# Kernel tuning notes

Hardware: AMD Instinct MI355X
Metric: run time of the kernel (lower is better)

The kernel has to match this reference:

```python
"""One layer of a bidirectional hybrid diffusion / flow-matching backbone over latent tokens.

Two parallel token-mixer branches (bidirectional gated DeltaNet, bidirectional Mamba-2 SSD) run on the
same adaLN-modulated RMSNormed input, sharing ONE combined input projection. Each branch is projected to
D_MODEL, the branches are merged with per-channel sigmoid gates (Griffin-style), followed by one output
projection. A SwiGLU FFN follows. The context sequence is an un-noised prefix of the trunk: it uses the
same weights, is modulated by c_ctx, reads only itself, and hands its final scan states (per direction)
to the latent scans.

Inputs : x (BATCH, SEQ, D_MODEL), c (BATCH, D_MODEL), ctx (BATCH, CTX_LEN, D_MODEL), c_ctx (D_MODEL,),
         plus per-layer parameters stacked along a leading DEPTH axis.
Output : latent stream (BATCH, SEQ, D_MODEL) after the final RMSNorm.
"""
import math
import numpy as np
import jax
import jax.numpy as jnp
from jax import lax

D_MODEL = 1024
BATCH = 4
SEQ = 8192
DEPTH = 1

CTX_LEN = 256
GRID_W = 64
EPS = 1e-6
CONV_K = 3
CHUNK = 64
N_DIR = 2
N_BRANCH = 2
GDN_HEADS = 8
GDN_DK = 128
GDN_DV = 128
GDN_QK = GDN_HEADS * GDN_DK
GDN_WIDTH = GDN_HEADS * GDN_DV
SSM_INNER = 2 * D_MODEL
SSM_HEAD_DIM = 64
SSM_HEADS = SSM_INNER // SSM_HEAD_DIM
SSM_GROUPS = 4
SSM_STATE = 128
SSM_XBC = SSM_INNER + 2 * SSM_GROUPS * SSM_STATE
D_FF = ((8 * D_MODEL // 3 + 255) // 256) * 256
IN_SIZES = (
    2 * GDN_QK + GDN_WIDTH,
    GDN_WIDTH,
    N_DIR * GDN_HEADS,
    N_DIR * GDN_HEADS,
    SSM_INNER,
    SSM_XBC,
    N_DIR * SSM_HEADS,
    N_BRANCH * D_MODEL,
)
D_IN_PROJ = sum(IN_SIZES)


def _split_cols(t, sizes):
    idx = np.cumsum(np.array(sizes))[:-1].tolist()
    return jnp.split(t, idx, axis=-1)


def _rmsnorm(x, w):
    x32 = x.astype(jnp.float32)
    y = x32 * lax.rsqrt(jnp.mean(x32 * x32, axis=-1, keepdims=True) + EPS)
    return y.astype(x.dtype) * w


def _l2norm(x):
    x32 = x.astype(jnp.float32)
    return (x32 * lax.rsqrt(jnp.sum(x32 * x32, axis=-1, keepdims=True) + EPS)).astype(x.dtype)


def _flip(t):
    return jnp.flip(t, axis=1)


def _dwconv_centred(u, w, b):
    pad = CONV_K // 2
    length = u.shape[-2]
    up = jnp.pad(u, [(0, 0)] * (u.ndim - 2) + [(pad, pad), (0, 0)])
    out = b
    for j in range(CONV_K):
        out = out + up[..., j:j + length, :] * w[j]
    return out


def _short_conv(u, w, b, latent):
    if latent:
        bsz, length, ch = u.shape
        rows = length // GRID_W
        return _dwconv_centred(u.reshape(bsz, rows, GRID_W, ch), w, b).reshape(bsz, length, ch)
    return _dwconv_centred(u, w, b)


def _to_chunks(t):
    bsz, length = t.shape[:2]
    return jnp.moveaxis(t.reshape(bsz, length // CHUNK, CHUNK, *t.shape[2:]), 1, 0)


def _from_chunks(t):
    t = jnp.moveaxis(t, 0, 1)
    return t.reshape(t.shape[0], t.shape[1] * t.shape[2], *t.shape[3:])


def _gdn_chunked(q, k, v, g, beta, s0):
    """Chunked gated delta rule. q,k (B,L,H,DK), v (B,L,H,DV), g log-decay (B,L,H), beta (B,L,H),
    s0 (B,H,DK,DV). S_t = a_t (I - b_t k_t k_t^T) S_{t-1} + b_t k_t v_t^T ;  o_t = S_t^T q_t."""
    out_dtype = v.dtype
    q, k, v, g, beta = (t.astype(jnp.float32) for t in (q, k, v, g, beta))
    idx = jnp.arange(CHUNK)
    incl = idx[:, None] >= idx[None, :]
    strict = idx[:, None] > idx[None, :]
    eye = jnp.eye(CHUNK, dtype=jnp.float32)

    def step(s, inp):
        qc, kc, vc, gc, bc = inp
        qh, kh, vh = (jnp.swapaxes(t, 1, 2) for t in (qc, kc, vc))
        gcum = jnp.cumsum(jnp.swapaxes(gc, 1, 2), axis=-1)
        bh = jnp.swapaxes(bc, 1, 2)[..., None]
        decay = jnp.exp(jnp.where(incl, gcum[..., :, None] - gcum[..., None, :], -jnp.inf))
        kb = kh * bh
        lower = jnp.where(strict, jnp.einsum('bhid,bhjd->bhij', kb, kh) * decay, 0.0) + eye
        rhs = jnp.concatenate([kb * jnp.exp(gcum)[..., None], vh * bh], axis=-1)
        sol = lax.linalg.triangular_solve(lower, rhs, left_side=True, lower=True, unit_diagonal=True)
        w_c, u_c = sol[..., :GDN_DK], sol[..., GDN_DK:]
        v_new = u_c - jnp.einsum('bhck,bhkv->bhcv', w_c, s)
        attn = jnp.einsum('bhik,bhjk->bhij', qh, kh) * decay
        o = (jnp.einsum('bhck,bhkv->bhcv', qh * jnp.exp(gcum)[..., None], s)
             + jnp.einsum('bhij,bhjv->bhiv', attn, v_new))
        g_last = gcum[..., -1:]
        s = (s * jnp.exp(g_last)[..., None]
             + jnp.einsum('bhck,bhcv->bhkv', kh * jnp.exp(g_last - gcum)[..., None], v_new))
        return s, jnp.swapaxes(o, 1, 2)

    s_fin, o = lax.scan(step, s0, tuple(_to_chunks(t) for t in (q, k, v, g, beta)))
    return _from_chunks(o).astype(out_dtype), s_fin


def _ssd_chunked(x, dt, a, bm, cm, h0):
    """Chunked Mamba-2 SSD with grouped B/C. x (B,L,H,P), dt (B,L,H), a (H,) negative,
    bm, cm (B,L,G,N), h0 (B,H,P,N).  h_t = exp(dt_t a) h_{t-1} + dt_t x_t B_t^T ;  y_t = h_t C_t."""
    out_dtype = x.dtype
    x, dt, bm, cm = (t.astype(jnp.float32) for t in (x, dt, bm, cm))
    bsz = x.shape[0]
    rep = SSM_HEADS // SSM_GROUPS
    idx = jnp.arange(CHUNK)
    incl = idx[:, None] >= idx[None, :]

    def step(h, inp):
        xc, dtc, bc, cc = inp
        acum = jnp.cumsum(jnp.swapaxes(dtc * a, 1, 2), axis=-1).reshape(bsz, SSM_GROUPS, rep, CHUNK)
        seg = jnp.exp(jnp.where(incl, acum[..., :, None] - acum[..., None, :], -jnp.inf))
        xdt = (xc * dtc[..., None]).reshape(bsz, CHUNK, SSM_GROUPS, rep, SSM_HEAD_DIM)
        cb = jnp.einsum('bign,bjgn->bgij', cc, bc)
        y_diag = jnp.einsum('bgij,bgrij,bjgrp->bigrp', cb, seg, xdt)
        hg = h.reshape(bsz, SSM_GROUPS, rep, SSM_HEAD_DIM, SSM_STATE)
        y_off = jnp.einsum('bign,bgrpn,bgri->bigrp', cc, hg, jnp.exp(acum))
        a_last = acum[..., -1:]
        new = jnp.einsum('bjgn,bgrj,bjgrp->bgrpn', bc, jnp.exp(a_last - acum), xdt)
        hg = hg * jnp.exp(a_last)[..., None] + new
        y = (y_diag + y_off).reshape(bsz, CHUNK, SSM_HEADS, SSM_HEAD_DIM)
        return hg.reshape(h.shape), y

    h_fin, y = lax.scan(step, h0, tuple(_to_chunks(t) for t in (x, dt, bm, cm)))
    return _from_chunks(y).astype(out_dtype), h_fin


def _gdn_bidir(q, k, v, g, beta, s_f, s_b):
    o_f, s_f = _gdn_chunked(q, k, v, g[:, :, 0], beta[:, :, 0], s_f)
    o_b, s_b = _gdn_chunked(_flip(q), _flip(k), _flip(v), _flip(g[:, :, 1]), _flip(beta[:, :, 1]), s_b)
    return o_f + _flip(o_b), s_f, s_b


def _ssd_bidir(xs, dt, a_log, bm, cm, h_f, h_b):
    a = -jnp.exp(a_log.astype(jnp.float32))
    y_f, h_f = _ssd_chunked(xs, dt[:, :, 0], a[0], bm, cm, h_f)
    y_b, h_b = _ssd_chunked(_flip(xs), _flip(dt[:, :, 1]), a[1], _flip(bm), _flip(cm), h_b)
    return y_f + _flip(y_b), h_f, h_b


def _mixer_inputs(h, latent, w_in, gdn_conv_w, gdn_conv_b, gdn_a_log, gdn_dt_bias,
                  ssm_conv_w, ssm_conv_b, ssm_dt_bias):
    bsz, length, _ = h.shape
    qkv, z_gdn, a_gdn, b_gdn, z_ssm, xbc, dt_raw, br_gate = _split_cols(h @ w_in, IN_SIZES)
    qkv = jax.nn.silu(_short_conv(qkv, gdn_conv_w, gdn_conv_b, latent))
    q, k, v = _split_cols(qkv, (GDN_QK, GDN_QK, GDN_WIDTH))
    q = _l2norm(q.reshape(bsz, length, GDN_HEADS, GDN_DK)) * GDN_DK ** -0.5
    k = _l2norm(k.reshape(bsz, length, GDN_HEADS, GDN_DK))
    v = v.reshape(bsz, length, GDN_HEADS, GDN_DV)
    g = -jnp.exp(gdn_a_log) * jax.nn.softplus(a_gdn.reshape(bsz, length, N_DIR, GDN_HEADS) + gdn_dt_bias)
    beta = jax.nn.sigmoid(b_gdn.reshape(bsz, length, N_DIR, GDN_HEADS))
    xbc = jax.nn.silu(_short_conv(xbc, ssm_conv_w, ssm_conv_b, latent))
    xs, bm, cm = _split_cols(xbc, (SSM_INNER, SSM_GROUPS * SSM_STATE, SSM_GROUPS * SSM_STATE))
    xs = xs.reshape(bsz, length, SSM_HEADS, SSM_HEAD_DIM)
    bm = bm.reshape(bsz, length, SSM_GROUPS, SSM_STATE)
    cm = cm.reshape(bsz, length, SSM_GROUPS, SSM_STATE)
    dt = jax.nn.softplus(dt_raw.reshape(bsz, length, N_DIR, SSM_HEADS) + ssm_dt_bias)
    return q, k, v, g, beta, z_gdn, xs, bm, cm, dt, z_ssm, br_gate


def _mixer_output(o_gdn, z_gdn, y_ssm, xs, z_ssm, br_gate, gdn_norm_w, ssm_d, ssm_norm_w,
                  w_br_gdn, w_br_ssm, w_out):
    bsz, length = o_gdn.shape[:2]
    o = _rmsnorm(o_gdn, gdn_norm_w) * jax.nn.silu(z_gdn.reshape(bsz, length, GDN_HEADS, GDN_DV))
    p_gdn = o.reshape(bsz, length, GDN_WIDTH) @ w_br_gdn
    y = (y_ssm + ssm_d[:, None] * xs).reshape(bsz, length, SSM_INNER) * jax.nn.silu(z_ssm)
    y = _rmsnorm(y.reshape(bsz, length, SSM_GROUPS, SSM_INNER // SSM_GROUPS),
                 ssm_norm_w.reshape(SSM_GROUPS, SSM_INNER // SSM_GROUPS)).reshape(bsz, length, SSM_INNER)
    p_ssm = y @ w_br_ssm
    gate_gdn, gate_ssm = jnp.split(br_gate, N_BRANCH, axis=-1)
    merged = jax.nn.sigmoid(gate_gdn) * p_gdn + jax.nn.sigmoid(gate_ssm) * p_ssm
    return merged @ w_out


def _swiglu(h, w_ffn_in, w_ffn_out):
    gate, up = jnp.split(h @ w_ffn_in, 2, axis=-1)
    return (jax.nn.silu(gate) * up) @ w_ffn_out


def setup_inputs(seed: int = 0) -> dict:
    key = jax.random.key(seed)
    ks = jax.random.split(key, 26)

    def nrm(i, shape, scale):
        return scale * jax.random.normal(ks[i], shape, jnp.float32)

    def gain(i, shape):
        return 1.0 + 0.02 * jax.random.normal(ks[i], shape, jnp.float32)

    def a_log(i, shape):
        return jnp.log(jax.random.uniform(ks[i], shape, jnp.float32, 1.0, 16.0))

    def dt_bias(i, shape):
        dt = jnp.exp(jax.random.uniform(ks[i], shape, jnp.float32, math.log(1e-3), math.log(1e-1)))
        return dt + jnp.log(-jnp.expm1(-dt))

    return {
        "x": nrm(0, (BATCH, SEQ, D_MODEL), 1.0),
        "c": nrm(1, (BATCH, D_MODEL), 1.0),
        "ctx": nrm(2, (BATCH, CTX_LEN, D_MODEL), 1.0),
        "c_ctx": nrm(3, (D_MODEL,), 1.0),
        "ada_w": nrm(4, (DEPTH, D_MODEL, 6 * D_MODEL), 0.5 * D_MODEL ** -0.5),
        "ada_b": nrm(5, (DEPTH, 6 * D_MODEL), 0.01),
        "norm1_w": gain(6, (DEPTH, D_MODEL)),
        "w_in": nrm(7, (DEPTH, D_MODEL, D_IN_PROJ), D_MODEL ** -0.5),
        "gdn_conv_w": nrm(8, (DEPTH, CONV_K, 2 * GDN_QK + GDN_WIDTH), CONV_K ** -0.5),
        "gdn_conv_b": nrm(9, (DEPTH, 2 * GDN_QK + GDN_WIDTH), 0.01),
        "gdn_a_log": a_log(10, (DEPTH, N_DIR, GDN_HEADS)),
        "gdn_dt_bias": dt_bias(11, (DEPTH, N_DIR, GDN_HEADS)),
        "gdn_norm_w": gain(12, (DEPTH, GDN_DV)),
        "ssm_conv_w": nrm(13, (DEPTH, CONV_K, SSM_XBC), CONV_K ** -0.5),
        "ssm_conv_b": nrm(14, (DEPTH, SSM_XBC), 0.01),
        "ssm_a_log": a_log(15, (DEPTH, N_DIR, SSM_HEADS)),
        "ssm_dt_bias": dt_bias(16, (DEPTH, N_DIR, SSM_HEADS)),
        "ssm_d": gain(17, (DEPTH, SSM_HEADS)),
        "ssm_norm_w": gain(18, (DEPTH, SSM_INNER)),
        "w_br_gdn": nrm(19, (DEPTH, GDN_WIDTH, D_MODEL), GDN_WIDTH ** -0.5),
        "w_br_ssm": nrm(20, (DEPTH, SSM_INNER, D_MODEL), SSM_INNER ** -0.5),
        "w_out": nrm(21, (DEPTH, D_MODEL, D_MODEL), D_MODEL ** -0.5),
        "norm2_w": gain(22, (DEPTH, D_MODEL)),
        "w_ffn_in": nrm(23, (DEPTH, D_MODEL, 2 * D_FF), D_MODEL ** -0.5),
        "w_ffn_out": nrm(24, (DEPTH, D_FF, D_MODEL), D_FF ** -0.5),
        "norm_f_w": gain(25, (D_MODEL,)),
    }


def reference(x, c, ctx, c_ctx, ada_w, ada_b, norm1_w, w_in, gdn_conv_w, gdn_conv_b, gdn_a_log,
              gdn_dt_bias, gdn_norm_w, ssm_conv_w, ssm_conv_b, ssm_a_log, ssm_dt_bias, ssm_d,
              ssm_norm_w, w_br_gdn, w_br_ssm, w_out, norm2_w, w_ffn_in, w_ffn_out, norm_f_w):
    bsz = x.shape[0]
    silu_c = jax.nn.silu(c)[:, None, :]
    silu_cc = jax.nn.silu(c_ctx)
    h_lat, h_ctx = x, ctx
    for i in range(DEPTH):
        sh1, sc1, g1, sh2, sc2, g2 = jnp.split(silu_c @ ada_w[i] + ada_b[i], 6, axis=-1)
        csh1, csc1, cg1, csh2, csc2, cg2 = jnp.split(silu_cc @ ada_w[i] + ada_b[i], 6, axis=-1)
        prm = (w_in[i], gdn_conv_w[i], gdn_conv_b[i], gdn_a_log[i], gdn_dt_bias[i],
               ssm_conv_w[i], ssm_conv_b[i], ssm_dt_bias[i])
        a_lat = _rmsnorm(h_lat, norm1_w[i]) * (1 + sc1) + sh1
        a_ctx = _rmsnorm(h_ctx, norm1_w[i]) * (1 + csc1) + csh1
        (cq, ck, cv, cgd, cbeta, cz_gdn, cxs, cbm, ccm, cdt, cz_ssm, cgate) = _mixer_inputs(a_ctx, False, *prm)
        (lq, lk, lv, lgd, lbeta, lz_gdn, lxs, lbm, lcm, ldt, lz_ssm, lgate) = _mixer_inputs(a_lat, True, *prm)
        s0 = jnp.zeros((bsz, GDN_HEADS, GDN_DK, GDN_DV), jnp.float32)
        h0 = jnp.zeros((bsz, SSM_HEADS, SSM_HEAD_DIM, SSM_STATE), jnp.float32)
        co_gdn, s_f, s_b = _gdn_bidir(cq, ck, cv, cgd, cbeta, s0, s0)
        lo_gdn, _, _ = _gdn_bidir(lq, lk, lv, lgd, lbeta, s_f, s_b)
        cy_ssm, hf, hb = _ssd_bidir(cxs, cdt, ssm_a_log[i], cbm, ccm, h0, h0)
        ly_ssm, _, _ = _ssd_bidir(lxs, ldt, ssm_a_log[i], lbm, lcm, hf, hb)
        out_prm = (gdn_norm_w[i], ssm_d[i], ssm_norm_w[i], w_br_gdn[i], w_br_ssm[i], w_out[i])
        h_lat = h_lat + g1 * _mixer_output(lo_gdn, lz_gdn, ly_ssm, lxs, lz_ssm, lgate, *out_prm)
        f_lat = _rmsnorm(h_lat, norm2_w[i]) * (1 + sc2) + sh2
        h_lat = h_lat + g2 * _swiglu(f_lat, w_ffn_in[i], w_ffn_out[i])
        if i < DEPTH - 1:
            h_ctx = h_ctx + cg1 * _mixer_output(co_gdn, cz_gdn, cy_ssm, cxs, cz_ssm, cgate, *out_prm)
            f_ctx = _rmsnorm(h_ctx, norm2_w[i]) * (1 + csc2) + csh2
            h_ctx = h_ctx + cg2 * _swiglu(f_ctx, w_ffn_in[i], w_ffn_out[i])
    return _rmsnorm(h_lat, norm_f_w)
```

## Files before the change

kernel.hip:

```cpp
#include <hip/hip_runtime.h>
#include <hip/hip_cooperative_groups.h>
#include <cstdio>
#include <cstdint>
namespace cg = cooperative_groups;


#ifndef MK_PER_PHASE
#define MK_PER_PHASE 0
#endif

#define LAS __attribute__((address_space(3)))
typedef unsigned short bf16_t;
typedef short bf16x8 __attribute__((ext_vector_type(8)));
typedef short bf16x4 __attribute__((ext_vector_type(4)));
typedef float f32x4 __attribute__((ext_vector_type(4)));
typedef float f32x2 __attribute__((ext_vector_type(2)));
typedef unsigned u32x4 __attribute__((ext_vector_type(4)));
typedef unsigned u32x2 __attribute__((ext_vector_type(2)));

constexpr int NB = 4, SEQ = 8192, DM = 1024, CTXL = 256;
constexpr int M_LAT = NB * SEQ, M_CTX = NB * CTXL, M_ALL = M_LAT + M_CTX;
constexpr int NCH_LAT = M_LAT / 64, NCH = M_ALL / 64;
constexpr int D_IN = 11360, N1A = 3328, N1B = 3072, NZ = 5120, DFF = 2816, NF1 = 2 * DFF;
constexpr int QKV_LD = 3072, XBC_LD = 3072, SMALL_LD = 96;
constexpr float EPS = 1e-6f;

constexpr size_t MiB = 1u << 20;
constexpr size_t WS_CTL = 0;
constexpr size_t WS_MOD = 1 * MiB;
constexpr size_t WS_PAR = 1 * MiB + 512 * 1024;
constexpr size_t WS_OST = 2 * MiB;
constexpr size_t WS_RAT = 12 * MiB;
constexpr size_t WS_OST_UNUSED = 0;
constexpr size_t WS_PS = 3 * MiB;
constexpr size_t WS_GC = 3 * MiB;
constexpr size_t WS_W1A = 14 * MiB;
constexpr size_t WS_W1B = WS_W1A + (size_t)N1A * 1024 * 2;
constexpr size_t WS_WZ = WS_W1B + (size_t)N1B * 1024 * 2;
constexpr size_t WS_WBG = WS_WZ + (size_t)NZ * 1024 * 2;
constexpr size_t WS_WBS = WS_WBG + (size_t)1024 * 1024 * 2;
constexpr size_t WS_WO = WS_WBS + (size_t)1024 * 2048 * 2;
constexpr size_t WS_WF1 = WS_WO + (size_t)1024 * 1024 * 2;
constexpr size_t WS_WF2 = WS_WF1 + (size_t)NF1 * 1024 * 2;
constexpr size_t WS_WEND = WS_WF2 + (size_t)1024 * DFF * 2;
static_assert(WS_WEND <= 61 * MiB, "weights");
constexpr size_t WS_SMALL = 61 * MiB;
constexpr size_t WS_A = 74 * MiB;
constexpr size_t WS_BIG = 140 * MiB;
constexpr size_t WS_QKV = WS_BIG;
constexpr size_t WS_XBC = WS_BIG;
constexpr size_t WS_TA = 338 * MiB;
constexpr size_t WS_Y = 384 * MiB;
constexpr size_t WS_GATES = 140 * MiB;
constexpr size_t WS_M1 = 268 * MiB;
constexpr size_t WS_P = 140 * MiB;
constexpr size_t WS_H1 = 204 * MiB;
constexpr size_t WS_F = 268 * MiB;
constexpr size_t WS_ACT = 336 * MiB;
constexpr size_t WS_END = 512 * MiB;

constexpr int LDS_BYTES = 160 * 1024;
constexpr int RING_BYTES = 131072;
constexpr int XL_OFF = RING_BYTES;

typedef __bf16 bf16x2_t __attribute__((ext_vector_type(2)));
__device__ __forceinline__ unsigned cvt_pk_bf16(float lo, float hi) { const f32x2 v = {lo, hi}; const bf16x2_t b = __builtin_convertvector(v, bf16x2_t); return __builtin_bit_cast(unsigned, b); }
__device__ __forceinline__ float bf2f(unsigned short h) { return __uint_as_float((unsigned)h << 16); }
__device__ __forceinline__ float bflo(unsigned w) { return __uint_as_float(w << 16); }
__device__ __forceinline__ float bfhi(unsigned w) { return __uint_as_float(w & 0xffff0000u); }
__device__ __forceinline__ bf16_t f2bf(float f) { return (bf16_t)(cvt_pk_bf16(f, 0.f) & 0xffffu); }
__device__ __forceinline__ float sigmoidf_(float x) { return __builtin_amdgcn_rcpf(1.f + __expf(-x)); }
__device__ __forceinline__ float siluf_(float x) { return x * __builtin_amdgcn_rcpf(1.f + __expf(-x)); }
__device__ __forceinline__ float softplusf_(float x) { return fmaxf(x, 0.f) + log1pf(expf(-fabsf(x))); }
__device__ __forceinline__ float wave_sum(float v) {
#pragma unroll
    for (int o = 1; o < 64; o <<= 1) v += __shfl_xor(v, o);
    return v;
}
__device__ __forceinline__ void unpack8(u32x4 w, float (&f)[8]) { f[0] = bflo(w.x); f[1] = bfhi(w.x); f[2] = bflo(w.y); f[3] = bfhi(w.y); f[4] = bflo(w.z); f[5] = bfhi(w.z); f[6] = bflo(w.w); f[7] = bfhi(w.w); }
__device__ __forceinline__ u32x4 pack8(const float (&f)[8]) { u32x4 w; w.x = cvt_pk_bf16(f[0], f[1]); w.y = cvt_pk_bf16(f[2], f[3]); w.z = cvt_pk_bf16(f[4], f[5]); w.w = cvt_pk_bf16(f[6], f[7]); return w; }

namespace pg8 {
#define PG8_LAS __attribute__((address_space(3)))
constexpr int BM = 256, BK = 64, HALF = 128, HTB = HALF * BK * 2  , STAGE_BYTES = 8 * HTB, NXCD = 8, WGM = 8;
__host__ __device__ __forceinline__ int lds_byte(int r, int c) { const int st = (r >> 4) * 2 + (c >> 5), rr = r & 15, cc = c & 31, ob = rr * 64 + cc * 2; return st * 1024 + (ob ^ (((ob >> 9) & 1) << 5)); }
__host__ __device__ __forceinline__ void stage_rc(int b, int& R, int& C) { const int st = b / 1024, sb = b % 1024, swz = sb ^ (((sb >> 9) & 1) << 5); R = (st >> 1) * 16 + swz / 64; C = (st & 1) * 32 + (swz % 64) / 2; }
__host__ __device__ __forceinline__ int perm32(int rho) { const int n = rho >> 4, i = rho & 15; return 8 * (i >> 2) + 4 * n + (i & 3); }
struct Unit { int pm, pn; };
struct Gemm { const bf16_t* A; const bf16_t* Bt; int M, N, K; };
struct StaticOrder {
    int nM, nN, nwg, G, c;
    __host__ __device__ void init(int M, int N, int G_, int c_) { nM = M / BM; nN = N / BM; nwg = nM * nN; G = G_; c = c_; }
    __host__ __device__ bool next(int i, Unit& u) const {
        const long L = (long)i * G + c; if (L >= nwg) return false;
        int wgid = (int)L; { const int q = nwg / NXCD, r = nwg % NXCD, xcd = wgid % NXCD, off = wgid / NXCD; wgid = (xcd < r ? xcd * (q + 1) : r * (q + 1) + (xcd - r) * q) + off; }
        const int nig = WGM * nN, gid = wgid / nig, fm = gid * WGM, gsz = (nM - fm) < WGM ? (nM - fm) : WGM;
        u.pm = fm + ((wgid % nig) % gsz); u.pn = (wgid % nig) / gsz; return true;
    }
    __device__ __forceinline__ void a_ready(const Unit&) const {}
    __device__ __forceinline__ void done(const Unit&) const {}
};
template <class Epi, class Sched, bool ALIGN_EPI = false, bool SP2 = false>
__device__ __forceinline__ void gemm_phase(PG8_LAS unsigned char* lds, const Gemm g, const Sched& S, const Epi& E) {
    const int tid = threadIdx.x, wid = __builtin_amdgcn_readfirstlane(tid >> 6), lane = tid & 63, wr = wid >> 2, wc = wid & 3, fr = lane & 15, fq = lane >> 4;
    const int K = g.K, nt = K / BK;
    unsigned voffA[2], voffB[2];
#pragma unroll
    for (int i = 0; i < 2; ++i) { int R, C; stage_rc(tid * 16 + i * 8192, R, C); const int Rb = Epi::PERM ? ((R & ~31) + perm32(R & 31)) : R;
        voffA[i] = (unsigned)(R * K + C) * 2u; voffB[i] = (unsigned)(Rb * K + C) * 2u; }
    const size_t kstep = (size_t)(BK * 2);
    const size_t hstep = (size_t)HALF * K * 2;
    const size_t tstep = 2 * hstep;
    const unsigned ldsw = (unsigned)wid * 1024u;
    const int aoff = lds_byte(wr * 64 + fr, fq * 8), boff = lds_byte(wc * 32 + fr, fq * 8);
#define PG8_SA(b, h) (((b) * 2 + (h)) * HTB)
#define PG8_SB(b, h) ((4 + (b) * 2 + (h)) * HTB)
#define PG8_STAGE(bufoff, gbase, voff) do { _Pragma("unroll") for (int _i = 0; _i < 2; ++_i) \
        __builtin_amdgcn_global_load_lds((const unsigned*)((const char*)(gbase) + (voff)[_i]), (PG8_LAS unsigned*)(lds + (bufoff) + ldsw + _i * 8192), 16, 0, 0); } while (0)
#define PG8_LDA(dst, b, h) do { _Pragma("unroll") for (int m = 0; m < 4; ++m) _Pragma("unroll") for (int k = 0; k < 2; ++k) dst[m][k] = *(const PG8_LAS bf16x8*)(lds + PG8_SA(b, h) + aoff + m * 2048 + k * 1024); } while (0)
#define PG8_LDB(dst, b, h) do { _Pragma("unroll") for (int n = 0; n < 2; ++n) _Pragma("unroll") for (int k = 0; k < 2; ++k) dst[n][k] = *(const PG8_LAS bf16x8*)(lds + PG8_SB(b, h) + boff + n * 2048 + k * 1024); } while (0)
#define PG8_MMA(ai, bj, At, Bt) do { __builtin_amdgcn_s_setprio(1); _Pragma("unroll") for (int m = 0; m < 4; ++m) _Pragma("unroll") for (int n = 0; n < 2; ++n) _Pragma("unroll") for (int k = 0; k < 2; ++k) \
        acc[ai][bj][m][n] = __builtin_amdgcn_mfma_f32_16x16x32_bf16(Bt[n][k], At[m][k], acc[ai][bj][m][n], 0, 0, 0); __builtin_amdgcn_s_setprio(0); } while (0)
#define PG8_WAIT_V(n) asm volatile("s_waitcnt vmcnt(" #n ")" ::: "memory")
#define PG8_WAIT_L(n) asm volatile("s_waitcnt lgkmcnt(" #n ")" ::: "memory")
#define PG8_BAR __builtin_amdgcn_s_barrier()
#define PG8_SCHED __builtin_amdgcn_sched_barrier(0)
    Unit cur, nxt; int ui = 0;
    if (!S.next(0, cur)) return;
#ifdef PG8_STAGGER
    { const int g_ = (blockIdx.x >> 3) & 3; for (int i_ = 0; i_ < g_ * PG8_STAGGER; ++i_) __builtin_amdgcn_s_sleep(127); }
#endif
    f32x4 acc[2][2][4][2];
#pragma unroll
    for (int a = 0; a < 2; ++a)
#pragma unroll
        for (int b = 0; b < 2; ++b)
#pragma unroll
            for (int m = 0; m < 4; ++m)
#pragma unroll
                for (int n = 0; n < 2; ++n) acc[a][b][m][n] = (f32x4){0.f, 0.f, 0.f, 0.f};
    bf16x8 At[4][2], B0[2][2], B1[2][2];
    const char* cA = (const char*)g.A + (size_t)cur.pm * tstep; const char* cB = (const char*)g.Bt + (size_t)cur.pn * tstep;
    S.a_ready(cur);
    if constexpr (SP2) {
        PG8_STAGE(PG8_SB(0, 0), cB, voffB); PG8_STAGE(PG8_SB(0, 1), cB + hstep, voffB); PG8_STAGE(PG8_SA(0, 0), cA, voffA); PG8_STAGE(PG8_SA(0, 1), cA + hstep, voffA);
        if (wr == 1) PG8_BAR;
        PG8_WAIT_V(2); PG8_BAR;
        PG8_STAGE(PG8_SB(1, 0), cB + kstep, voffB); PG8_STAGE(PG8_SA(1, 0), cA + kstep, voffA); PG8_STAGE(PG8_SB(1, 1), cB + hstep + kstep, voffB);
        PG8_WAIT_V(6); PG8_BAR;
    } else {
        PG8_STAGE(PG8_SB(0, 0), cB, voffB); PG8_STAGE(PG8_SA(0, 0), cA, voffA); PG8_STAGE(PG8_SB(0, 1), cB + hstep, voffB); PG8_STAGE(PG8_SA(0, 1), cA + hstep, voffA);
        if (wr == 1) PG8_BAR;
        PG8_WAIT_V(4); PG8_BAR;
        PG8_STAGE(PG8_SB(1, 0), cB + kstep, voffB); PG8_STAGE(PG8_SA(1, 0), cA + kstep, voffA); PG8_STAGE(PG8_SB(1, 1), cB + hstep + kstep, voffB);
        PG8_WAIT_V(6); PG8_BAR;
    }
    for (;;) {
        const bool has_next = S.next(ui + 1, nxt);
        const char* nA = has_next ? (const char*)g.A + (size_t)nxt.pm * tstep : cA; const char* nB = has_next ? (const char*)g.Bt + (size_t)nxt.pn * tstep : cB;
        for (int t = 0; t < nt; t += 2) {
            const bool last = (t == nt - 2);
            const char* a1 = cA + (size_t)(t + 1) * kstep;
            const char* a2 = last ? nA : cA + (size_t)(t + 2) * kstep; const char* b2 = last ? nB : cB + (size_t)(t + 2) * kstep;
            const char* a3 = a2 + kstep; const char* b3 = b2 + kstep;
            if (last && has_next) S.a_ready(nxt);
            if constexpr (Epi::KSCALE) { if (t == 8 || t == 16 || t == 24) E.kscale(acc, cur, t >> 3, wr, fr); }
            if constexpr (SP2) {
            PG8_LDB(B0, 0, 0); PG8_LDB(B1, 0, 1); PG8_SCHED; PG8_LDA(At, 0, 0); PG8_STAGE(PG8_SA(1, 1), a1 + hstep, voffA);
            PG8_WAIT_V(8); PG8_WAIT_L(0); PG8_BAR; PG8_MMA(0, 0, At, B0); PG8_MMA(0, 1, At, B1); PG8_BAR; PG8_SCHED;
            PG8_LDA(At, 0, 1); PG8_STAGE(PG8_SB(0, 0), b2, voffB); PG8_STAGE(PG8_SB(0, 1), b2 + hstep, voffB); PG8_STAGE(PG8_SA(0, 0), a2, voffA);
            PG8_WAIT_V(8); PG8_WAIT_L(0); PG8_BAR; PG8_MMA(1, 0, At, B0); PG8_MMA(1, 1, At, B1); PG8_BAR; PG8_SCHED;
            PG8_LDB(B0, 1, 0); PG8_LDB(B1, 1, 1); PG8_SCHED; PG8_LDA(At, 1, 0); PG8_STAGE(PG8_SA(0, 1), a2 + hstep, voffA);
            PG8_WAIT_V(8); PG8_WAIT_L(0); PG8_BAR; PG8_MMA(0, 0, At, B0); PG8_MMA(0, 1, At, B1); PG8_BAR; PG8_SCHED;
            PG8_LDA(At, 1, 1); PG8_STAGE(PG8_SB(1, 0), b3, voffB); PG8_STAGE(PG8_SB(1, 1), b3 + hstep, voffB); PG8_STAGE(PG8_SA(1, 0), a3, voffA);
            PG8_WAIT_V(8); PG8_WAIT_L(0); PG8_BAR; PG8_MMA(1, 0, At, B0); PG8_MMA(1, 1, At, B1); PG8_BAR; PG8_SCHED;
            } else {
            PG8_LDB(B0, 0, 0); PG8_SCHED; PG8_LDA(At, 0, 0); PG8_STAGE(PG8_SA(1, 1), a1 + hstep, voffA);
            PG8_WAIT_L(8); PG8_BAR; PG8_WAIT_L(0); PG8_MMA(0, 0, At, B0); PG8_BAR; PG8_SCHED;
            PG8_LDB(B1, 0, 1); PG8_STAGE(PG8_SB(0, 0), b2, voffB);
            PG8_BAR; PG8_WAIT_L(0); PG8_MMA(0, 1, At, B1); PG8_BAR;
            PG8_LDA(At, 0, 1); PG8_STAGE(PG8_SA(0, 0), a2, voffA);
            PG8_BAR; PG8_WAIT_L(0); PG8_MMA(1, 0, At, B0); PG8_BAR; PG8_SCHED;
            PG8_STAGE(PG8_SB(0, 1), b2 + hstep, voffB);
            PG8_WAIT_V(6); PG8_BAR; PG8_MMA(1, 1, At, B1); PG8_BAR;
            PG8_LDB(B0, 1, 0); PG8_SCHED; PG8_LDA(At, 1, 0); PG8_STAGE(PG8_SA(0, 1), a2 + hstep, voffA);
            PG8_WAIT_L(8); PG8_BAR; PG8_WAIT_L(0); PG8_MMA(0, 0, At, B0); PG8_BAR; PG8_SCHED;
            PG8_LDB(B1, 1, 1); PG8_STAGE(PG8_SB(1, 0), b3, voffB);
            PG8_BAR; PG8_WAIT_L(0); PG8_MMA(0, 1, At, B1); PG8_BAR;
            PG8_LDA(At, 1, 1); PG8_STAGE(PG8_SA(1, 0), a3, voffA);
            PG8_BAR; PG8_WAIT_L(0); PG8_MMA(1, 0, At, B0); PG8_BAR; PG8_SCHED;
            PG8_STAGE(PG8_SB(1, 1), b3 + hstep, voffB);
            PG8_WAIT_V(6); PG8_BAR; PG8_MMA(1, 1, At, B1); PG8_BAR;
            }
        }
        if constexpr (ALIGN_EPI) { if (wr == 0) PG8_BAR; }
        if constexpr (!Epi::AFTER_DRAIN) { E(acc, cur, wr, wc, fr, fq); S.done(cur); }
        if (!has_next) break;
#pragma unroll
        for (int a = 0; a < 2; ++a)
#pragma unroll
            for (int b = 0; b < 2; ++b)
#pragma unroll
                for (int m = 0; m < 4; ++m)
#pragma unroll
                    for (int n = 0; n < 2; ++n) acc[a][b][m][n] = (f32x4){0.f, 0.f, 0.f, 0.f};
        cur = nxt; cA = nA; cB = nB; ++ui;
        if constexpr (ALIGN_EPI) { if (wr == 1) PG8_BAR; }
    }
    PG8_WAIT_V(0);
    if constexpr (!ALIGN_EPI) { if (wr == 0) PG8_BAR; }
    PG8_BAR;
    if constexpr (Epi::AFTER_DRAIN) { E.fused(acc, cur, wr, wc, fr, fq, lds, wid, lane); S.done(cur); }
#undef PG8_SA
#undef PG8_SB
#undef PG8_STAGE
#undef PG8_LDA
#undef PG8_LDB
#undef PG8_MMA
#undef PG8_WAIT_V
#undef PG8_WAIT_L
#undef PG8_BAR
#undef PG8_SCHED
}
}

using pg8::Unit; using pg8::HALF; using pg8::BM;
#define ACC_T const f32x4 (&acc)[2][2][4][2]
#define EPI_FOR_AI_M _Pragma("unroll") for (int ai = 0; ai < 2; ++ai) _Pragma("unroll") for (int m = 0; m < 4; ++m)
__device__ __forceinline__ void acc8(ACC_T, int ai, int bj, int m, float (&v)[8]) {
    const f32x4 a = acc[ai][bj][m][0], b = acc[ai][bj][m][1];
    v[0] = a[0]; v[1] = a[1]; v[2] = a[2]; v[3] = a[3]; v[4] = b[0]; v[5] = b[1]; v[6] = b[2]; v[7] = b[3];
}
__device__ __forceinline__ void ld8f(const float* p, float (&v)[8]) { const f32x4 a = *(const f32x4*)p, b = *(const f32x4*)(p + 4); v[0] = a[0]; v[1] = a[1]; v[2] = a[2]; v[3] = a[3]; v[4] = b[0]; v[5] = b[1]; v[6] = b[2]; v[7] = b[3]; }
__device__ __forceinline__ void st8f(float* p, const float (&v)[8]) { *(f32x4*)p = (f32x4){v[0], v[1], v[2], v[3]}; *(f32x4*)(p + 4) = (f32x4){v[4], v[5], v[6], v[7]}; }
__device__ __forceinline__ void ld8b(const bf16_t* p, float (&v)[8]) { unpack8(*(const u32x4*)p, v); }
__device__ __forceinline__ void st8b(bf16_t* p, const float (&v)[8]) { *(u32x4*)p = pack8(v); }
__device__ __forceinline__ float fq_sum(float s) { s += __shfl_xor(s, 16); s += __shfl_xor(s, 32); return s; }

__device__ __forceinline__ float rot_prev(float v) { return __builtin_bit_cast(float, __builtin_amdgcn_update_dpp(0, __builtin_bit_cast(int, v), 0x121, 0xf, 0xf, false)); }
__device__ __forceinline__ float rot_next(float v) { return __builtin_bit_cast(float, __builtin_amdgcn_update_dpp(0, __builtin_bit_cast(int, v), 0x12f, 0xf, 0xf, false)); }
struct EpiConv {
    static constexpr bool PERM = true, AFTER_DRAIN = false, KSCALE = false;
    bf16_t* out; int ldc; const float* cw; const float* cb; int nconv_tiles;
    float* small; const float* par;
    LAS float* xl;
    __device__ __forceinline__ void operator()(ACC_T, const Unit& u, int wr, int wc, int fr_in, int fq_in) const {
        int fr = fr_in, fq = fq_in; asm volatile("" : "+v"(fr), "+v"(fq));
        const int lane = fr + 16 * fq;
        if (u.pn < nconv_tiles) {
            const bool ctx = u.pm >= (M_LAT / BM);
            {
                const int t = threadIdx.x, arr = t >> 7, c2 = 2 * (t & 127);
                const float* src = (arr < 3 ? cw + arr * ldc : cb) + u.pn * BM + c2;
                *(LAS f32x2*)(xl + 2048 + arr * 256 + c2) = *(const f32x2*)src;
            }
            if (ctx) {
#pragma unroll
                for (int ai = 0; ai < 2; ++ai) { const int g = 2 * ai + wr;
#pragma unroll
                    for (int bj = 0; bj < 2; ++bj) { const int c = 128 * bj + 32 * wc + 8 * fq; float v[8];
                        if (fr == 0) { acc8(acc, ai, bj, 0, v);
#pragma unroll
                            for (int e = 0; e < 8; ++e) xl[(g * 2 + 0) * 256 + c + e] = v[e]; }
                        if (fr == 15) { acc8(acc, ai, bj, 3, v);
#pragma unroll
                            for (int e = 0; e < 8; ++e) xl[(g * 2 + 1) * 256 + c + e] = v[e]; } } }
            }
            asm volatile("s_waitcnt vmcnt(0) lgkmcnt(0)" ::: "memory"); __builtin_amdgcn_s_barrier(); asm volatile("" ::: "memory");
#pragma unroll
            for (int bj = 0; bj < 2; ++bj) {
                const int ct = 128 * bj + 32 * wc + 8 * fq, c0 = u.pn * BM + ct;
#pragma unroll
                for (int ai = 0; ai < 2; ++ai) {
                    const int g = 2 * ai + wr;
                    unsigned pk[4][4];
#pragma unroll
                    for (int hf = 0; hf < 2; ++hf) {
                        const LAS float* wl = xl + 2048 + ct + 4 * hf; const f32x4 w0 = *(const LAS f32x4*)wl, w1 = *(const LAS f32x4*)(wl + 256), w2 = *(const LAS f32x4*)(wl + 512), bb = *(const LAS f32x4*)(wl + 768);
                        f32x4 bp = {0.f, 0.f, 0.f, 0.f}, bn = {0.f, 0.f, 0.f, 0.f};
                        if (ctx) {
                            if (g > 0 && fr == 0) bp = *(const LAS f32x4*)(xl + ((g - 1) * 2 + 1) * 256 + ct + 4 * hf);
                            if (g < 3 && fr == 15) bn = *(const LAS f32x4*)(xl + ((g + 1) * 2 + 0) * 256 + ct + 4 * hf);
                        }
                        f32x4 Rm1 = bp, Xc = acc[ai][bj][0][hf], Lc;
#pragma unroll
                        for (int e = 0; e < 4; ++e) Lc[e] = rot_next(Xc[e]);
#pragma unroll
                        for (int m = 0; m < 4; ++m) {
                            f32x4 Rc, Ln = bn, Xn = Xc, o;
                            if (m < 3) Xn = acc[ai][bj][m < 3 ? m + 1 : 3][hf];
#pragma unroll
                            for (int e = 0; e < 4; ++e) { Rc[e] = rot_prev(Xc[e]); if (m < 3) Ln[e] = rot_next(Xn[e]); }
#pragma unroll
                            for (int e = 0; e < 4; ++e) {
                                const float pv = (fr > 0) ? Rc[e] : Rm1[e];
                                const float nv = (fr < 15) ? Lc[e] : Ln[e];
                                o[e] = siluf_(bb[e] + w0[e] * pv + w1[e] * Xc[e] + w2[e] * nv);
                            }
                            pk[m][2 * hf] = cvt_pk_bf16(o[0], o[1]); pk[m][2 * hf + 1] = cvt_pk_bf16(o[2], o[3]);
                            Rm1 = Rc; Lc = Ln; Xc = Xn;
                        }
                    }
#pragma unroll
                    for (int m = 0; m < 4; ++m) { const size_t row = (size_t)u.pm * BM + ai * HALF + wr * 64 + m * 16 + fr;
                        *(u32x4*)(out + row * ldc + c0) = (u32x4){pk[m][0], pk[m][1], pk[m][2], pk[m][3]}; }
                }
            }
        } else {
            if (wc < 3) {
                const int c0 = 32 * wc + 8 * fq; const bool is_beta = (c0 >= 16) && (c0 < 32);
                float p0[8], p1[8]; ld8f(par + c0, p0); ld8f(par + 96 + c0, p1);
                EPI_FOR_AI_M {
                    float v[8], o[8]; acc8(acc, ai, 0, m, v);
#pragma unroll
                    for (int e = 0; e < 8; ++e) o[e] = is_beta ? sigmoidf_(v[e]) : p0[e] * softplusf_(v[e] + p1[e]);
                    const size_t row = (size_t)u.pm * BM + ai * HALF + wr * 64 + m * 16 + fr;
                    st8f(small + row * SMALL_LD + c0, o);
                }
            }
        }
    }
};

struct EpiZ {
    static constexpr bool PERM = true, AFTER_DRAIN = false, KSCALE = false;
    bf16_t* of; const bf16_t* ob; const float* ost; const float* gnw;
    bf16_t* y; float* ps;
    bf16_t* gates;
    __device__ __forceinline__ void operator()(ACC_T, const Unit& u, int wr, int wc, int fr, int fq) const {
        const size_t row0 = (size_t)u.pm * BM + wr * 64 + fr;
        if (u.pn < 4) {
#pragma unroll
            for (int bj = 0; bj < 2; ++bj) {
                const int c0 = u.pn * BM + 128 * bj + 32 * wc + 8 * fq, head = 2 * u.pn + bj; float w[8]; ld8f(gnw + (c0 & 127), w);
#pragma unroll
                for (int hf = 0; hf < 2; ++hf) {
                    u32x4 a[4], b[4]; float rs[4];
#pragma unroll
                    for (int m = 0; m < 4; ++m) { const size_t row = row0 + hf * HALF + m * 16; a[m] = *(const u32x4*)(of + row * 1024 + c0); b[m] = *(const u32x4*)(ob + row * 1024 + c0); rs[m] = ost[row * 8 + head]; }
#pragma unroll
                    for (int m = 0; m < 4; ++m) { const size_t row = row0 + hf * HALF + m * 16;
                        float z[8], fa[8], fb[8], o[8]; acc8(acc, hf, bj, m, z); unpack8(a[m], fa); unpack8(b[m], fb);
#pragma unroll
                        for (int e = 0; e < 8; ++e) o[e] = (fa[e] + fb[e]) * rs[m] * w[e] * siluf_(z[e]);
                        st8b(of + row * 1024 + c0, o); }
                }
            }
        } else if (u.pn < 12) {
#pragma unroll
            for (int bj = 0; bj < 2; ++bj) {
                const int c0 = (u.pn - 4) * BM + 128 * bj + 32 * wc + 8 * fq;
                u32x4 a[8];
#pragma unroll
                for (int g = 0; g < 8; ++g) { const size_t row = row0 + (g >> 2) * HALF + (g & 3) * 16; a[g] = *(const u32x4*)(y + row * 2048 + c0); }
#pragma unroll
                for (int g = 0; g < 8; ++g) { const size_t row = row0 + (g >> 2) * HALF + (g & 3) * 16;
                    float z[8], fa[8], o[8]; acc8(acc, g >> 2, bj, g & 3, z); unpack8(a[g], fa);
                    float sq = 0.f;
#pragma unroll
                    for (int e = 0; e < 8; ++e) { o[e] = fa[e] * siluf_(z[e]); sq += o[e] * o[e]; }
                    st8b(y + row * 2048 + c0, o);
                    sq = fq_sum(sq);
                    if (fq == 0) ps[row * 64 + (c0 >> 5)] = sq; }
            }
        } else {
#pragma unroll
            for (int bj = 0; bj < 2; ++bj) {
                const int c0 = (u.pn - 12) * BM + 128 * bj + 32 * wc + 8 * fq;
                EPI_FOR_AI_M {
                    const size_t row = (size_t)u.pm * BM + ai * HALF + wr * 64 + m * 16 + fr;
                    float z[8], o[8]; acc8(acc, ai, bj, m, z);
#pragma unroll
                    for (int e = 0; e < 8; ++e) o[e] = sigmoidf_(z[e]);
                    st8b(gates + row * 2048 + c0, o);
                }
            }
        }
    }
};

template <int SECOND> struct EpiBR {
    static constexpr bool PERM = true, AFTER_DRAIN = false, KSCALE = SECOND != 0;
    const bf16_t* gates; bf16_t* m1; bf16_t* merged; const float* rat;
    __device__ __forceinline__ void kscale(f32x4 (&acc)[2][2][4][2], const Unit& u, int g, int wr, int fr) const {
#pragma unroll
        for (int ai = 0; ai < 2; ++ai)
#pragma unroll
            for (int m = 0; m < 4; ++m) { const float r = rat[((size_t)u.pm * BM + ai * HALF + wr * 64 + m * 16 + fr) * 4 + (g - 1)];
#pragma unroll
                for (int bj = 0; bj < 2; ++bj)
#pragma unroll
                    for (int n = 0; n < 2; ++n) acc[ai][bj][m][n] = acc[ai][bj][m][n] * r; }
    }
    __device__ __forceinline__ void operator()(ACC_T, const Unit& u, int wr, int wc, int fr, int fq) const {
        const size_t row0 = (size_t)u.pm * BM + wr * 64 + fr;
#pragma unroll
        for (int bj = 0; bj < 2; ++bj) {
            const int c0 = u.pn * BM + 128 * bj + 32 * wc + 8 * fq;
#pragma unroll
            for (int hf = 0; hf < 2; ++hf) {
                u32x4 gv[4], av[4];
#pragma unroll
                for (int m = 0; m < 4; ++m) { const size_t row = row0 + hf * HALF + m * 16; gv[m] = *(const u32x4*)(gates + row * 2048 + (SECOND ? 1024 : 0) + c0); if (SECOND) av[m] = *(const u32x4*)(m1 + row * 1024 + c0); }
#pragma unroll
                for (int m = 0; m < 4; ++m) { const size_t row = row0 + hf * HALF + m * 16;
                    float p[8], gg[8], o[8]; acc8(acc, hf, bj, m, p); unpack8(gv[m], gg);
                    if (SECOND) { float a[8]; unpack8(av[m], a); const float r3 = rat[row * 4 + 3];
#pragma unroll
                        for (int e = 0; e < 8; ++e) o[e] = a[e] + gg[e] * (p[e] * r3);
                        st8b(merged + row * 1024 + c0, o);
                    } else {
#pragma unroll
                        for (int e = 0; e < 8; ++e) o[e] = gg[e] * p[e];
                        st8b(m1 + row * 1024 + c0, o);
                    } }
            }
        }
    }
};

template <bool IN_BF, bool OUT_BF> struct EpiRes {
    static constexpr bool PERM = true, AFTER_DRAIN = false, KSCALE = false;
    const void* base_; void* out_; const float* gate; float* ps;
    __device__ __forceinline__ void operator()(ACC_T, const Unit& u, int wr, int wc, int fr, int fq) const {
        const int b = u.pm / (SEQ / BM); const size_t row0 = (size_t)u.pm * BM + wr * 64 + fr;
#pragma unroll
        for (int bj = 0; bj < 2; ++bj) {
            const int c0 = u.pn * BM + 128 * bj + 32 * wc + 8 * fq; float g[8]; ld8f(gate + (size_t)b * 6144 + c0, g);
#pragma unroll
            for (int hf = 0; hf < 2; ++hf) {
                f32x4 x0[4], x1[4];
#pragma unroll
                for (int m = 0; m < 4; ++m) { const size_t row = row0 + hf * HALF + m * 16;
                    if constexpr (IN_BF) { float t[8]; ld8b((const bf16_t*)base_ + row * 1024 + c0, t); x0[m] = (f32x4){t[0], t[1], t[2], t[3]}; x1[m] = (f32x4){t[4], t[5], t[6], t[7]}; }
                    else { const float* base = (const float*)base_; x0[m] = *(const f32x4*)(base + row * 1024 + c0); x1[m] = *(const f32x4*)(base + row * 1024 + c0 + 4); } }
#pragma unroll
                for (int m = 0; m < 4; ++m) { const size_t row = row0 + hf * HALF + m * 16;
                    float p[8], o[8]; acc8(acc, hf, bj, m, p);
                    float sq = 0.f;
#pragma unroll
                    for (int e = 0; e < 8; ++e) { o[e] = (e < 4 ? x0[m][e & 3] : x1[m][e & 3]) + g[e] * p[e]; sq += o[e] * o[e]; }
                    if constexpr (OUT_BF) st8b((bf16_t*)out_ + row * 1024 + c0, o); else st8f((float*)out_ + row * 1024 + c0, o);
                    sq = fq_sum(sq);
                    if (fq == 0) ps[row * 32 + (c0 >> 5)] = sq; }
            }
        }
    }
};

struct EpiFF1 {
    static constexpr bool PERM = true, AFTER_DRAIN = false, KSCALE = false;
    bf16_t* act;
    __device__ __forceinline__ void operator()(ACC_T, const Unit& u, int wr, int wc, int fr, int fq) const {
        const int c0 = u.pn * 128 + 32 * wc + 8 * fq;
        EPI_FOR_AI_M {
            const size_t row = (size_t)u.pm * BM + ai * HALF + wr * 64 + m * 16 + fr;
            float g[8], up[8], o[8]; acc8(acc, ai, 0, m, g); acc8(acc, ai, 1, m, up);
#pragma unroll
            for (int e = 0; e < 8; ++e) o[e] = siluf_(g[e]) * up[e];
            st8b(act + row * DFF + c0, o);
        }
    }
};

struct EpiP {
    static constexpr bool PERM = true, AFTER_DRAIN = false, KSCALE = false;
    bf16_t* out; const float* gate;
    __device__ __forceinline__ void operator()(ACC_T, const Unit& u, int wr, int wc, int fr, int fq) const {
        const int b = u.pm / (SEQ / BM);
#pragma unroll
        for (int bj = 0; bj < 2; ++bj) {
            const int c0 = u.pn * BM + 128 * bj + 32 * wc + 8 * fq; float g[8]; ld8f(gate + (size_t)b * 6144 + c0, g);
            EPI_FOR_AI_M {
                const size_t row = (size_t)u.pm * BM + ai * HALF + wr * 64 + m * 16 + fr;
                float p[8], o[8]; acc8(acc, ai, bj, m, p);
#pragma unroll
                for (int e = 0; e < 8; ++e) o[e] = g[e] * p[e];
                st8b(out + row * 1024 + c0, o);
            }
        }
    }
};

struct EpiNull {
    static constexpr bool PERM = true, AFTER_DRAIN = false, KSCALE = false;
    __device__ __forceinline__ void operator()(ACC_T, const Unit& u, int wr, int wc, int fr, int fq) const {
#pragma unroll
        for (int ai = 0; ai < 2; ++ai)
#pragma unroll
            for (int bj = 0; bj < 2; ++bj)
#pragma unroll
                for (int m = 0; m < 4; ++m) { asm volatile("" :: "v"(acc[ai][bj][m][0])); asm volatile("" :: "v"(acc[ai][bj][m][1])); }
    }
};

struct Args {
    const float* in[26];
    float* out; unsigned char* ws;
    int ph_lo, ph_hi;
};
enum In { I_X = 0, I_C, I_CTX, I_CCTX, I_ADAW, I_ADAB, I_N1W, I_WIN, I_GCW, I_GCB, I_GALOG, I_GDTB, I_GNW, I_SCW, I_SCB, I_SALOG, I_SDTB, I_SD, I_SNW, I_WBG, I_WBS, I_WO, I_N2W, I_WF1, I_WF2, I_NFW };

#define KARG_PTR(off) (*(const unsigned long long volatile __attribute__((address_space(4)))*)((const __attribute__((address_space(4))) char*)__builtin_amdgcn_kernarg_segment_ptr() + (off)))
#define GAS __attribute__((address_space(1)))
#define KIN(i) ((const float*)(const GAS float*)KARG_PTR(8 * (i)))
#define KOUT() ((float*)(GAS float*)KARG_PTR(208))
#define KWS() ((unsigned char*)(GAS unsigned char*)KARG_PTR(216))
#define LDS_WAIT() asm volatile("s_waitcnt lgkmcnt(0)" ::: "memory")

#define XB_TMO      128
#define XB_XCNT(j)  (256  + 64 * (j))
#define XB_XSUB(j)  (1280 + 64 * (j))
#define XB_XGEN(j)  (2304 + 64 * (j))
#define XB_TOP      3328
#define XB_TOPGEN   3392
#define XCD_BAR_WORDS 3456
#define XB_SPIN_CAP (1u << 18)

__device__ __forceinline__ unsigned xb_ld(unsigned* p)              { return __hip_atomic_load(p, __ATOMIC_RELAXED, __HIP_MEMORY_SCOPE_AGENT); }
__device__ __forceinline__ unsigned xb_add(unsigned* p, unsigned v) { return __hip_atomic_fetch_add(p, v, __ATOMIC_RELAXED, __HIP_MEMORY_SCOPE_AGENT); }
__device__ __forceinline__ unsigned xb_xcc_id() { return (unsigned)__builtin_amdgcn_s_getreg((3 << 11) | 20) & 0xFu; }
#define XB_SPIN(cond, bar) do { unsigned _sp = 0; while (cond) { __builtin_amdgcn_s_sleep(1); \
    if ((++_sp & 255u) == 0u) { if (xb_ld(&(bar)[XB_TMO])) break; if (_sp > XB_SPIN_CAP) { atomicAdd(&(bar)[XB_TMO], 1u); break; } } } } while (0)

struct XcdBarrier {
    unsigned* bar; unsigned x;
    volatile LAS unsigned* st;
};

__device__ __forceinline__ XcdBarrier xcd_barrier_post(unsigned* bar, volatile LAS unsigned* st) {
    XcdBarrier b; b.bar = bar; b.x = xb_xcc_id(); b.st = st;
    if (threadIdx.x == 0) (void)xb_add(&bar[XB_XCNT(b.x)], 1u);
    return b;
}
__device__ __forceinline__ void xcd_barrier_complete(unsigned* bar, unsigned x, unsigned& nloc, unsigned& nx) {
    const unsigned G = gridDim.x * gridDim.y * gridDim.z;
    unsigned sum, cnt, mine, sp = 0u;
    for (;;) {
        sum = 0u; cnt = 0u; mine = 0u;
#pragma unroll
        for (unsigned j = 0; j < 16; ++j) { const unsigned c = xb_ld(&bar[XB_XCNT(j)]); sum += c; cnt += (c > 0u) ? 1u : 0u; mine = (j == x) ? c : mine; }
        if (sum == G) break;
        __builtin_amdgcn_s_sleep(1);
        if ((++sp & 255u) == 0u) { if (xb_ld(&bar[XB_TMO])) break; if (sp > XB_SPIN_CAP) { atomicAdd(&bar[XB_TMO], 1u); break; } }
    }
    nloc = mine > 0u ? mine : 1u; nx = cnt > 0u ? cnt : 1u;
}

__device__ __forceinline__ void xcd_barrier(const XcdBarrier& b) {
    asm volatile("s_waitcnt vmcnt(0)" ::: "memory");
    __syncthreads();
    if (threadIdx.x == 0) {
        unsigned* bar = b.bar;
        __builtin_amdgcn_s_waitcnt(0);
        unsigned nloc = b.st[0], nx = b.st[1];
        if (nloc == 0u) { xcd_barrier_complete(bar, b.x, nloc, nx); b.st[0] = nloc; b.st[1] = nx; }
        const unsigned old = xb_add(&bar[XB_XSUB(b.x)], 1u);
        const unsigned gen = old / nloc;
        if (old + 1u == (gen + 1u) * nloc) {
            __builtin_amdgcn_fence(__ATOMIC_RELEASE, "agent");
            asm volatile("s_waitcnt vmcnt(0)" ::: "memory");
            const unsigned og = xb_add(&bar[XB_TOP], 1u);
            const unsigned tg = og / nx;
            if (og + 1u == (tg + 1u) * nx) xb_add(&bar[XB_TOPGEN], 1u);
            else XB_SPIN(xb_ld(&bar[XB_TOPGEN]) == tg, bar);
            __builtin_amdgcn_fence(__ATOMIC_ACQUIRE, "agent");
            xb_add(&bar[XB_XGEN(b.x)], 1u);
            asm volatile("s_waitcnt vmcnt(0)" ::: "memory");
        } else {
            XB_SPIN(xb_ld(&bar[XB_XGEN(b.x)]) == gen, bar);
            __builtin_amdgcn_fence(__ATOMIC_ACQUIRE, "agent");
            asm volatile("s_waitcnt vmcnt(0)" ::: "memory");
        }
    }
    __syncthreads();
}

__device__ __forceinline__ f32x4 mma16(bf16x8 a, bf16x8 b, f32x4 c) { return __builtin_amdgcn_mfma_f32_16x16x32_bf16(a, b, c, 0, 0, 0); }
__device__ __forceinline__ bf16x8 frag_std(const LAS bf16_t* X, int pitch, int r0, int c0, int lane) {
    return *(const LAS bf16x8*)(X + (r0 + (lane & 15)) * pitch + c0 + 8 * (lane >> 4));
}
__device__ __forceinline__ bf16x8 frag_perm(const LAS bf16_t* X, int pitch, int r0, int c0, int lane) {
    const LAS bf16_t* p = X + (r0 + (lane & 15)) * pitch + c0 + 4 * (lane >> 4);
    const bf16x4 a = *(const LAS bf16x4*)p, b = *(const LAS bf16x4*)(p + 16);
    return (bf16x8){a[0], a[1], a[2], a[3], b[0], b[1], b[2], b[3]};
}
__device__ __forceinline__ bf16x8 acc_frag(f32x4 lo, f32x4 hi) {
    u32x4 w; w.x = cvt_pk_bf16(lo[0], lo[1]); w.y = cvt_pk_bf16(lo[2], lo[3]); w.z = cvt_pk_bf16(hi[0], hi[1]); w.w = cvt_pk_bf16(hi[2], hi[3]);
    return __builtin_bit_cast(bf16x8, w);
}
__device__ __forceinline__ int chunk_row0(int ci) { return ci < NCH_LAT ? ci * 64 : M_LAT + (ci - NCH_LAT) * 64; }

__device__ __forceinline__ void transpose_item(const float* W, int Nsrc, int K, int src_c0, bf16_t* WT, int dst_r0, LAS float* scr, int kb, int lane, const float* kscale = nullptr) {
    const int k0 = 64 * kb;
#pragma unroll 8
    for (int i = 0; i < 32; ++i) { const int kk = 2 * i + (lane >> 5); scr[kk * 33 + (lane & 31)] = W[(size_t)(k0 + kk) * Nsrc + src_c0 + (lane & 31)] * (kscale ? kscale[k0 + kk] : 1.0f); }
    LDS_WAIT(); asm volatile("" ::: "memory");
    const int c = lane & 7;
#pragma unroll
    for (int j = 0; j < 4; ++j) { const int n = (lane >> 3) + 8 * j; const LAS float* s = scr + (8 * c) * 33 + n;
        u32x4 o; o.x = cvt_pk_bf16(s[0 * 33], s[1 * 33]); o.y = cvt_pk_bf16(s[2 * 33], s[3 * 33]); o.z = cvt_pk_bf16(s[4 * 33], s[5 * 33]); o.w = cvt_pk_bf16(s[6 * 33], s[7 * 33]);
        *(u32x4*)(WT + (size_t)(dst_r0 + n) * K + k0 + 8 * c) = o; }
    LDS_WAIT(); asm volatile("" ::: "memory");
}
__device__ __forceinline__ bool seg_item(int& it, const float* W, int Nsrc, int K, int src_c0, bf16_t* WT, int dst_r0, int ncols, LAS float* scr, int lane, const float* kscale = nullptr) {
    const int nblk = ncols / 32, n_items = (K / 64) * nblk;
    if (it >= n_items) { it -= n_items; return false; }
    const int kb = it / nblk, nb = it % nblk;
    transpose_item(W, Nsrc, K, src_c0 + 32 * nb, WT, dst_r0 + 32 * nb, scr, kb, lane, kscale);
    return true;
}
constexpr int N_ITEMS_W1A = 16 * ((3072 + 32 + 64) / 32);
constexpr int N_ITEMS_ALL = 16 * (D_IN / 32) + 16 * 32 + 32 * 32 + 16 * 32 + 16 * (NF1 / 32) + 44 * 32;
__device__ __forceinline__ void weight_convert(LAS unsigned char* lds, int item_lo, int item_hi, int gw, int NGW) {
    const int lane = threadIdx.x & 63, wave = threadIdx.x >> 6; unsigned char* ws = KWS();
    LAS float* scr = (LAS float*)(lds + wave * 8704);
    const float* win = KIN(I_WIN);
    bf16_t* W1A = (bf16_t*)(ws + WS_W1A); bf16_t* W1B = (bf16_t*)(ws + WS_W1B); bf16_t* WZ = (bf16_t*)(ws + WS_WZ);
    bf16_t* WBG = (bf16_t*)(ws + WS_WBG); bf16_t* WBS = (bf16_t*)(ws + WS_WBS); bf16_t* WO = (bf16_t*)(ws + WS_WO);
    bf16_t* WF1 = (bf16_t*)(ws + WS_WF1); bf16_t* WF2 = (bf16_t*)(ws + WS_WF2);
    for (int it0 = item_lo + gw; it0 < item_hi; it0 += NGW) {
        int it = it0;
        if (seg_item(it, win, D_IN, 1024, 0, W1A, 0, 3072, scr, lane)) continue;
        if (seg_item(it, win, D_IN, 1024, 4096, W1A, 3072, 32, scr, lane)) continue;
        if (seg_item(it, win, D_IN, 1024, 9248, W1A, 3104, 64, scr, lane)) continue;
        if (seg_item(it, win, D_IN, 1024, 6176, W1B, 0, 3072, scr, lane)) continue;
        if (seg_item(it, win, D_IN, 1024, 3072, WZ, 0, 1024, scr, lane)) continue;
        if (seg_item(it, win, D_IN, 1024, 4128, WZ, 1024, 2048, scr, lane)) continue;
        if (seg_item(it, win, D_IN, 1024, 9312, WZ, 3072, 2048, scr, lane)) continue;
        if (seg_item(it, KIN(I_WBG), 1024, 1024, 0, WBG, 0, 1024, scr, lane)) continue;
        if (seg_item(it, KIN(I_WBS), 1024, 2048, 0, WBS, 0, 1024, scr, lane, KIN(I_SNW))) continue;
        if (seg_item(it, KIN(I_WO), 1024, 1024, 0, WO, 0, 1024, scr, lane)) continue;
        if (it < 16 * (NF1 / 32)) {
            const int nblk = NF1 / 32, kb = it / nblk, db = it % nblk, pn = db >> 3, wi = db & 7;
            const int src = (wi < 4) ? (128 * pn + 32 * wi) : (DFF + 128 * pn + 32 * (wi - 4));
            transpose_item(KIN(I_WF1), NF1, 1024, src, WF1, 32 * db, scr, kb, lane); continue; }
        it -= 16 * (NF1 / 32);
        seg_item(it, KIN(I_WF2), 1024, DFF, 0, WF2, 0, 1024, scr, lane);
    }
}
__device__ __forceinline__ void p0_prologue(const Args& a, LAS unsigned char* lds) {
    const int tid = threadIdx.x, lane = tid & 63, wave = tid >> 6, G = gridDim.x;
    unsigned char* ws = KWS();
    if (blockIdx.x < 96) {
        LAS float* cs = (LAS float*)(lds + 81920);
        LAS float* red = (LAS float*)(lds + 81920 + 20480);
        for (int idx = tid; idx < 5 * 1024; idx += 512) { const int r = idx >> 10, k = idx & 1023; const float v = r < 4 ? KIN(I_C)[r * 1024 + k] : KIN(I_CCTX)[k]; cs[idx] = v / (1.f + expf(-v)); }
        __syncthreads();
        const int col = 64 * blockIdx.x + lane; const float* aw = KIN(I_ADAW);
        float acc[5] = {0.f, 0.f, 0.f, 0.f, 0.f};
        for (int k0 = 128 * wave; k0 < 128 * wave + 128; k0 += 32) {
            float wv[32];
#pragma unroll
            for (int j = 0; j < 32; ++j) wv[j] = aw[(size_t)(k0 + j) * 6144 + col];
#pragma unroll
            for (int j = 0; j < 32; ++j)
#pragma unroll
                for (int r = 0; r < 5; ++r) acc[r] += cs[r * 1024 + k0 + j] * wv[j]; }
#pragma unroll
        for (int r = 0; r < 5; ++r) red[(wave * 5 + r) * 64 + lane] = acc[r];
        __syncthreads();
        if (wave == 0) { float* mod = (float*)(ws + WS_MOD); const float bias = KIN(I_ADAB)[col];
#pragma unroll
            for (int r = 0; r < 5; ++r) { float s = bias;
#pragma unroll
                for (int w = 0; w < 8; ++w) s += red[(w * 5 + r) * 64 + lane];
                mod[r * 6144 + col] = s; } }
        __syncthreads();
    }
    if (blockIdx.x == 96 && tid < 96) {
        float* par = (float*)(ws + WS_PAR); float p0, p1;
        if (tid < 16) { p0 = -expf(KIN(I_GALOG)[tid]); p1 = KIN(I_GDTB)[tid]; } else if (tid < 32) { p0 = 0.f; p1 = 0.f; } else { p0 = 1.f; p1 = KIN(I_SDTB)[tid - 32]; }
        par[tid] = p0; par[96 + tid] = p1; }
    if (blockIdx.x >= 96) weight_convert(lds, 0, N_ITEMS_W1A, (blockIdx.x - 96) * 8 + wave, (G - 96) * 8);
    bf16_t* W1A = (bf16_t*)(ws + WS_W1A);
    { u32x4* z = (u32x4*)(W1A + (size_t)3168 * 1024); const int n16 = 160 * 1024 * 2 / 16;
      for (int i = blockIdx.x * 512 + tid; i < n16; i += G * 512) z[i] = (u32x4){0u, 0u, 0u, 0u}; }
}

__device__ __forceinline__ void p1_norm_mod(const Args& a) {
    const int lane = threadIdx.x & 63, wave = threadIdx.x >> 6; const int gw = blockIdx.x * 8 + wave, NGW = gridDim.x * 8;
    const float* mod = (const float*)(KWS() + WS_MOD); bf16_t* A = (bf16_t*)(KWS() + WS_A); const float* X = KIN(I_X); const float* CX = KIN(I_CTX);
    for (int bt = gw; bt < M_ALL / 4; bt += NGW) {
        const int row0 = 4 * bt; const float* src = row0 < M_LAT ? X + (size_t)row0 * 1024 : CX + (size_t)(row0 - M_LAT) * 1024; const int r = row0 < M_LAT ? row0 / SEQ : 4;
        f32x4 v[4][4];
#pragma unroll
        for (int i = 0; i < 4; ++i)
#pragma unroll
            for (int j = 0; j < 4; ++j) v[i][j] = *(const f32x4*)(src + (size_t)i * 1024 + 4 * lane + 256 * j);
        f32x4 sc[4], sh[4];
#pragma unroll
        for (int j = 0; j < 4; ++j) { const int c = 4 * lane + 256 * j; const f32x4 w = *(const f32x4*)(KIN(I_N1W) + c), s1 = *(const f32x4*)(mod + r * 6144 + 1024 + c);
            sc[j] = w * (s1 + 1.0f); sh[j] = *(const f32x4*)(mod + r * 6144 + c); }
#pragma unroll
        for (int i = 0; i < 4; ++i) { float ss = 0.f;
#pragma unroll
            for (int j = 0; j < 4; ++j) ss += (v[i][j][0] * v[i][j][0] + v[i][j][1] * v[i][j][1]) + (v[i][j][2] * v[i][j][2] + v[i][j][3] * v[i][j][3]);
            const float rstd = rsqrtf(wave_sum(ss) * (1.f / 1024.f) + EPS);
#pragma unroll
            for (int j = 0; j < 4; ++j) { const f32x4 o = v[i][j] * rstd * sc[j] + sh[j]; u32x2 w; w.x = cvt_pk_bf16(o[0], o[1]); w.y = cvt_pk_bf16(o[2], o[3]);
                *(u32x2*)(A + (size_t)(row0 + i) * 1024 + 4 * lane + 256 * j) = w; } }
    }
}

constexpr int GCV = 264;
constexpr int KP = 136, TP = 72;
__device__ __forceinline__ f32x4 mma4f(float a, float b, f32x4 c) { return __builtin_amdgcn_mfma_f32_16x16x4f32(a, b, c, 0, 0, 0); }
template <int V> __device__ __forceinline__ void gdn_prep_phase(LAS unsigned char* lds) {
    const int tid = threadIdx.x, lane = tid & 63, wave = __builtin_amdgcn_readfirstlane(tid >> 6), n = lane & 15, q = lane >> 4;
    bf16_t* QKV = (bf16_t*)(KWS() + WS_QKV); const float* SM = (const float*)(KWS() + WS_SMALL);
    float* GC = (float*)(KWS() + ((V & 8) ? 472 * MiB : WS_GC)); bf16_t* TA = (V & 8) ? (bf16_t*)KOUT() : (bf16_t*)(KWS() + WS_TA);
    LAS bf16_t* Ks = (LAS bf16_t*)lds;
    LAS bf16_t* Qs = Ks + 64 * KP;
    LAS float* As = (LAS float*)lds;
    LAS float* KK = (LAS float*)(lds + 34816);
    LAS float* QK = KK + 64 * 68;
    LAS float* Tf = KK;
    LAS bf16_t* Ps = (LAS bf16_t*)(lds + 2 * 34816);
    LAS float* Rs = (LAS float*)(lds + 2 * 34816 + 36864);
    LAS float* gcs = Rs + 2 * 16 * 68;
    LAS float* bts = gcs + 128;
    LAS float* rks = bts + 128;
    LAS float* rqs = rks + 64;
    float gsave = 0.f, bsave = 0.f;
    const int row = tid >> 3, seg = tid & 7;
    u32x4 pq0, pq1, pk0, pk1; float pg = 0.f, pb = 0.f;
#define PREP_ISSUE(unit_) do { const int ci_ = (unit_) >> 3, h_ = (unit_) & 7, row0_ = chunk_row0(ci_); \
        const bf16_t* qp_ = QKV + (size_t)(row0_ + row) * QKV_LD + 128 * h_ + 16 * seg; pq0 = *(const u32x4*)qp_; pq1 = *(const u32x4*)(qp_ + 8); pk0 = *(const u32x4*)(qp_ + 1024); pk1 = *(const u32x4*)(qp_ + 1032); \
        if (wave < 2) { const int srow_ = row0_ + (wave ? 63 - lane : lane); pg = SM[(size_t)srow_ * SMALL_LD + 8 * wave + h_]; pb = SM[(size_t)srow_ * SMALL_LD + 16 + 8 * wave + h_]; } } while (0)
    int unit = blockIdx.x;
    if (unit < NCH * 8) PREP_ISSUE(unit);
    for (; unit < NCH * 8; unit += gridDim.x) {
        const int ci = unit >> 3, h = unit & 7, row0 = chunk_row0(ci);
        {
          float q0[8], q1[8], k0[8], k1[8]; unpack8(pq0, q0); unpack8(pq1, q1); unpack8(pk0, k0); unpack8(pk1, k1);
          float sq = 0.f, sk = 0.f;
#pragma unroll
          for (int e = 0; e < 8; ++e) { sq += q0[e] * q0[e] + q1[e] * q1[e]; sk += k0[e] * k0[e] + k1[e] * k1[e]; }
          sq += __shfl_xor(sq, 1); sq += __shfl_xor(sq, 2); sq += __shfl_xor(sq, 4);
          sk += __shfl_xor(sk, 1); sk += __shfl_xor(sk, 2); sk += __shfl_xor(sk, 4);
          const float rq = rsqrtf(sq + EPS) * 0.08838834764831845f, rk = rsqrtf(sk + EPS);
#pragma unroll
          for (int e = 0; e < 8; ++e) { q0[e] *= rq; q1[e] *= rq; k0[e] *= rk; k1[e] *= rk; }
          const u32x4 wq0 = pack8(q0), wq1 = pack8(q1), wk0 = pack8(k0), wk1 = pack8(k1);
          if (seg == 0) { rks[row] = rk; rqs[row] = rq; }
          *(LAS u32x4*)(Qs + row * KP + 16 * seg) = wq0; *(LAS u32x4*)(Qs + row * KP + 16 * seg + 8) = wq1;
          *(LAS u32x4*)(Ks + row * KP + 16 * seg) = wk0; *(LAS u32x4*)(Ks + row * KP + 16 * seg + 8) = wk1; }
        if (wave < 2) { const int d = wave; float g = pg;
#pragma unroll
            for (int o = 1; o < 64; o <<= 1) { const float t = __shfl_up(g, o); if (lane >= o) g += t; }
            gcs[d * 64 + lane] = g; bts[d * 64 + lane] = pb; gsave = g; bsave = pb; }
        if (unit + (int)gridDim.x < NCH * 8) PREP_ISSUE(unit + gridDim.x);
        __syncthreads();
        if (wave < 2) { const int d = wave, pr = d ? 63 - lane : lane; const float g = gsave, gl = __shfl(g, 63), rkk = rks[pr], rqq = rqs[pr], eg = __expf(g);
            float* gv = GC + ((size_t)(ci * 8 + h) * 2 + d) * GCV; gv[lane] = eg * rkk; gv[64 + lane] = __expf(gl - g) * rkk; gv[128 + lane] = bsave; gv[192 + lane] = eg * rqq; if (lane == 63) gv[256] = eg; }
        if (!(V & 4)) for (int t = wave * 4; t < wave * 4 + 4; ++t) { const int which = t >> 4, mi = (t >> 2) & 3, ni = t & 3;
            const LAS bf16_t* Am = which ? Qs : Ks; f32x4 c = {0.f, 0.f, 0.f, 0.f};
#pragma unroll
            for (int ks = 0; ks < 4; ++ks) c = mma16(frag_std(Am, KP, 16 * mi, 32 * ks, lane), frag_std(Ks, KP, 16 * ni, 32 * ks, lane), c);
            LAS float* D = which ? QK : KK;
#pragma unroll
            for (int r = 0; r < 4; ++r) D[(16 * mi + 4 * q + r) * 68 + 16 * ni + n] = c[r]; }
        __syncthreads();
        { float av[2][8]; u32x4 at[2];
#pragma unroll
          for (int t = 0; t < 2; ++t) { const int item = tid + 512 * t, d = item >> 9, i = (item >> 3) & 63, j8 = item & 7; const int si = d ? 63 - i : i;
            if (V & 2) { for (int e = 0; e < 8; ++e) av[t][e] = 0.f; at[t] = (u32x4){0u, 0u, 0u, 0u}; continue; }
            float kk[8], qk[8], gj[8];
            { const int c0 = d ? 56 - 8 * j8 : 8 * j8; const f32x4 a0 = *(const LAS f32x4*)(KK + si * 68 + c0), a1 = *(const LAS f32x4*)(KK + si * 68 + c0 + 4), b0 = *(const LAS f32x4*)(QK + si * 68 + c0), b1 = *(const LAS f32x4*)(QK + si * 68 + c0 + 4);
              const f32x4 g0 = *(const LAS f32x4*)(gcs + d * 64 + 8 * j8), g1 = *(const LAS f32x4*)(gcs + d * 64 + 8 * j8 + 4);
#pragma unroll
              for (int e = 0; e < 4; ++e) { gj[e] = g0[e]; gj[4 + e] = g1[e];
                  if (d) { kk[e] = a1[3 - e]; kk[4 + e] = a0[3 - e]; qk[e] = b1[3 - e]; qk[4 + e] = b0[3 - e]; } else { kk[e] = a0[e]; kk[4 + e] = a1[e]; qk[e] = b0[e]; qk[4 + e] = b1[e]; } } }
            const float gi = gcs[d * 64 + i], bi = bts[d * 64 + i]; float tt[8];
#pragma unroll
            for (int e = 0; e < 8; ++e) { const int j = 8 * j8 + e; const float dec = (j <= i) ? __expf(gi - gj[e]) : 0.f;
                av[t][e] = (j < i) ? bi * kk[e] * dec : 0.f; tt[e] = qk[e] * dec; }
            at[t] = pack8(tt); }
          __syncthreads();
#pragma unroll
          for (int t = 0; t < 2; ++t) { const int item = tid + 512 * t, d = item >> 9, i = (item >> 3) & 63, j8 = item & 7;
            *(LAS f32x4*)(As + (d * 64 + i) * 68 + 8 * j8) = (f32x4){av[t][0], av[t][1], av[t][2], av[t][3]}; *(LAS f32x4*)(As + (d * 64 + i) * 68 + 8 * j8 + 4) = (f32x4){av[t][4], av[t][5], av[t][6], av[t][7]};
            *(LAS u32x4*)(Ps + ((2 * d + 1) * 64 + i) * TP + 8 * j8) = at[t]; } }
        __syncthreads();
        if (wave < 2 && !(V & 1)) { const int d = wave; const LAS float* Ad = As + d * 64 * 68; LAS float* Td = Tf + d * 64 * 68; LAS float* Rd = Rs + d * 16 * 68;
            {
                float t[16];
#pragma unroll
                for (int r = 0; r < 16; ++r) { float s0 = (r == n) ? 1.f : 0.f, s1 = 0.f;
#pragma unroll
                    for (int j = 0; j < r; ++j) { const float a = Ad[(16 * q + r) * 68 + 16 * q + j]; if (j & 1) s1 -= a * t[j]; else s0 -= a * t[j]; }
                    t[r] = s0 + s1; Td[(16 * q + r) * 68 + 16 * q + n] = t[r]; } }
            asm volatile("s_waitcnt lgkmcnt(0)" ::: "memory");
#pragma unroll
            for (int i = 1; i < 4; ++i) {
#pragma unroll
                for (int j = 0; j < i; ++j) { f32x4 c = {0.f, 0.f, 0.f, 0.f};
#pragma unroll
                    for (int k4 = 4 * j; k4 < 4 * i; ++k4) c = mma4f(Ad[(16 * i + n) * 68 + 4 * k4 + q], Td[(4 * k4 + q) * 68 + 16 * j + n], c);
#pragma unroll
                    for (int r = 0; r < 4; ++r) Rd[(4 * q + r) * 68 + 16 * j + n] = c[r]; }
                asm volatile("s_waitcnt lgkmcnt(0)" ::: "memory");
#pragma unroll
                for (int j = 0; j < i; ++j) { f32x4 c = {0.f, 0.f, 0.f, 0.f};
#pragma unroll
                    for (int k4 = 0; k4 < 4; ++k4) c = mma4f(Td[(16 * i + n) * 68 + 16 * i + 4 * k4 + q], Rd[(4 * k4 + q) * 68 + 16 * j + n], c);
#pragma unroll
                    for (int r = 0; r < 4; ++r) Td[(16 * i + 4 * q + r) * 68 + 16 * j + n] = -c[r]; }
                asm volatile("s_waitcnt lgkmcnt(0)" ::: "memory");
            } }
        __syncthreads();
#pragma unroll
        for (int t = 0; t < 2; ++t) { const int item = tid + 512 * t, d = item >> 9, i = (item >> 3) & 63, j8 = item & 7; float tt[8];
            const f32x4 a0 = *(const LAS f32x4*)(Tf + (d * 64 + i) * 68 + 8 * j8), a1 = *(const LAS f32x4*)(Tf + (d * 64 + i) * 68 + 8 * j8 + 4);
#pragma unroll
            for (int e = 0; e < 8; ++e) { const int j = 8 * j8 + e; const float v = e < 4 ? a0[e & 3] : a1[e & 3]; tt[e] = (j < i) ? v : (j == i ? 1.f : 0.f); }
            *(LAS u32x4*)(Ps + ((2 * d) * 64 + i) * TP + 8 * j8) = pack8(tt); }
        __syncthreads();
        for (int e = tid; e < 2048; e += 512) { const int dm = e >> 9, i = (e >> 3) & 63, c8 = e & 7;
            *(u32x4*)(TA + ((((size_t)(ci * 8 + h) * 4 + dm) * 4096 + i * 64 + 8 * c8) & ((V & 8) ? (size_t)0x3ffffff : ~(size_t)0))) = *(const LAS u32x4*)(Ps + (dm * 64 + i) * TP + 8 * c8); }
        __syncthreads();
    }
#undef PREP_ISSUE
}

typedef short v4i16_t __attribute__((ext_vector_type(4)));
__device__ __forceinline__ bf16x4 tr4(const LAS bf16_t* p) { return __builtin_bit_cast(bf16x4, __builtin_amdgcn_ds_read_tr16_b64_v4i16((LAS v4i16_t*)p)); }
__device__ __forceinline__ bf16x8 frag_tr_perm(const LAS bf16_t* X, int pitch, int r0, int c0, int lane) {
    const int i = lane & 15, q = lane >> 4; const LAS bf16_t* p = X + (r0 + 4 * q + (i >> 2)) * pitch + c0 + 4 * (i & 3);
    const bf16x4 a = tr4(p), b = tr4(p + 16 * pitch); return (bf16x8){a[0], a[1], a[2], a[3], b[0], b[1], b[2], b[3]};
}
__device__ __forceinline__ bf16x8 frag_tr_std(const LAS bf16_t* X, int pitch, int r0, int c0, int lane) {
    const int i = lane & 15, q = lane >> 4; const LAS bf16_t* p = X + (r0 + 8 * q + (i >> 2)) * pitch + c0 + 4 * (i & 3);
    const bf16x4 a = tr4(p), b = tr4(p + 4 * pitch); return (bf16x8){a[0], a[1], a[2], a[3], b[0], b[1], b[2], b[3]};
}
__device__ __forceinline__ int Pmap(int t, int i) { return 32 * (t >> 1) + 8 * (i >> 2) + 4 * (t & 1) + (i & 3); }
__device__ __forceinline__ bf16x8 frag_rowP(const LAS bf16_t* X, int pitch, int t, int c0, int lane) {
    return *(const LAS bf16x8*)(X + Pmap(t, lane & 15) * pitch + c0 + 8 * (lane >> 4));
}
__device__ __forceinline__ bf16x8 frag_trP(const LAS bf16_t* X, int pitch, int r0, int t, int lane) {
    const int i = lane & 15, q = lane >> 4; const LAS bf16_t* p = X + (r0 + 8 * q + (i >> 2)) * pitch + 32 * (t >> 1) + 8 * (i & 3) + 4 * (t & 1);
    const bf16x4 a = tr4(p), b = tr4(p + 4 * pitch); return (bf16x8){a[0], a[1], a[2], a[3], b[0], b[1], b[2], b[3]};
}
__device__ __forceinline__ u32x2 pack4(f32x4 v) { u32x2 w; w.x = cvt_pk_bf16(v[0], v[1]); w.y = cvt_pk_bf16(v[2], v[3]); return w; }
__device__ __forceinline__ f32x4 unpack4(u32x2 w) { return (f32x4){bflo(w.x), bfhi(w.x), bflo(w.y), bfhi(w.y)}; }
__device__ __forceinline__ f32x4 bf4f(bf16x4 v) { return (f32x4){bf2f((bf16_t)v[0]), bf2f((bf16_t)v[1]), bf2f((bf16_t)v[2]), bf2f((bf16_t)v[3])}; }


#define SBAR __builtin_amdgcn_sched_barrier(0);
#define WG_BARRIER() do { asm volatile("s_waitcnt lgkmcnt(0)" ::: "memory"); __builtin_amdgcn_s_barrier(); asm volatile("" ::: "memory"); } while (0)
template <int V> __device__ __forceinline__ void gdn_scan_phase(LAS unsigned char* lds) {
    if (blockIdx.x >= NB * 8 * 2 * 2) {
        if (V == 0) weight_convert(lds, N_ITEMS_W1A, N_ITEMS_ALL, (blockIdx.x - NB * 8 * 2 * 2) * 8 + (threadIdx.x >> 6), (gridDim.x - NB * 8 * 2 * 2) * 8);
        return; }
    const int tid = threadIdx.x, lane = tid & 63, wave = __builtin_amdgcn_readfirstlane(tid >> 6), n = lane & 15, q = lane >> 4;
    const int unit = (blockIdx.x & 7) * 8 + ((blockIdx.x >> 3) >> 1), half = (blockIdx.x >> 3) & 1;
    const int b = unit >> 4, h = (unit >> 1) & 7, d = unit & 1, dvl = 16 * (wave & 3), dv0 = 64 * half + dvl;
    constexpr int BUFB = 2 * 64 * 128 * 2 + 3 * 64 * 64 * 2 + 1280;
#define GSW_K(r_) ((((r_) & 3) << 2) ^ ((((r_) >> 3) & 1) * 3) ^ ((((r_) >> 4) & 1) * 2))
#define GSW_Q(r_) ((r_) & 15)
#define GSW_V(r_) (((((r_) >> 1) & 1) << 1) | ((((r_) >> 3) & 1) << 2))
#define GSW_T(r_) ((((r_) >> 1) & 1) | ((((r_) >> 3) & 1) << 1) | ((((r_) >> 4) & 1) << 2))
#define GSW_A(r_) (((r_) >> 1) & 7)
#define GDN_CHUNK(s_, ci_, row0_) do { if ((s_) < 4) { const int cc_ = d ? 3 - (s_) : (s_); ci_ = NCH_LAT + 4 * b + cc_; row0_ = M_LAT + CTXL * b + 64 * cc_; } \
        else { const int cc_ = d ? 127 - ((s_) - 4) : ((s_) - 4); ci_ = 128 * b + cc_; row0_ = SEQ * b + 64 * cc_; } } while (0)
    if (wave >= 4) {
        const int lt = tid & 127, pair = (wave - 4) >> 1;
        const auto rQ = __builtin_amdgcn_make_buffer_rsrc((void*)(KWS() + WS_QKV), (short)0, (int)((size_t)M_ALL * QKV_LD * 2), 0x00020000);
        const auto rT = __builtin_amdgcn_make_buffer_rsrc((void*)(KWS() + WS_TA), (short)0, (int)((size_t)NCH * 8 * 4 * 4096 * 2), 0x00020000);
        const auto rG = __builtin_amdgcn_make_buffer_rsrc((void*)(KWS() + WS_GC), (short)0, (int)((size_t)NCH * 8 * 2 * GCV * 4), 0x00020000);
        const int vqk = ((d ? 7 - (lt >> 4) : (lt >> 4)) * QKV_LD + 8 * (lt & 15)) * 2, vv_ = ((d ? 15 - (lt >> 3) : (lt >> 3)) * QKV_LD + 8 * (lt & 7)) * 2;
        const int vt = ((lt >> 3) * 64 + 8 * (lt & 7)) * 2, vg0 = lt * 4, vg1 = (128 + lt) * 4, vg2 = (256 + (lt & 3)) * 4;
        u32x4 rq[8], rk[8], rv[4], rt[4], ra[4]; float rc0 = 0.f, rc1 = 0.f, rc2 = 0.f;
        LAS bf16_t* Kw = (LAS bf16_t*)(lds + (1 - pair) * BUFB);
#define BL128(r_, v_, s_) __builtin_bit_cast(u32x4, __builtin_amdgcn_raw_buffer_load_b128(r_, v_, s_, 0))
#define GDN_ISSUE(s_) do { int ci_, row0_; GDN_CHUNK(s_, ci_, row0_); \
            _Pragma("unroll") for (int i_ = 0; i_ < 8; ++i_) { const int so_ = ((row0_ + (d ? 56 - 8 * i_ : 8 * i_)) * QKV_LD + 128 * h) * 2; rq[i_] = BL128(rQ, vqk, so_); rk[i_] = BL128(rQ, vqk, so_ + 2048); } \
            _Pragma("unroll") for (int i_ = 0; i_ < 4; ++i_) { const int so_ = ((row0_ + (d ? 48 - 16 * i_ : 16 * i_)) * QKV_LD + 2048 + 128 * h + 64 * half) * 2; rv[i_] = BL128(rQ, vv_, so_); \
                const int st_ = (((ci_ * 8 + h) * 4 + 2 * d) * 4096 + 16 * i_ * 64) * 2; rt[i_] = BL128(rT, vt, st_); ra[i_] = BL128(rT, vt, st_ + 8192); } \
            { const int sg_ = ((ci_ * 8 + h) * 2 + d) * GCV * 4; rc0 = __builtin_bit_cast(float, __builtin_amdgcn_raw_buffer_load_b32(rG, vg0, sg_, 0)); rc1 = __builtin_bit_cast(float, __builtin_amdgcn_raw_buffer_load_b32(rG, vg1, sg_, 0)); rc2 = __builtin_bit_cast(float, __builtin_amdgcn_raw_buffer_load_b32(rG, vg2, sg_, 0)); } } while (0)
#define GDN_WRITE() do { \
            _Pragma("unroll") for (int i_ = 0; i_ < 8; ++i_) { const int p_ = lt + 128 * i_, pos_ = p_ >> 4, c16_ = p_ & 15; \
                *(LAS u32x4*)(Kw + pos_ * 128 + 8 * (c16_ ^ GSW_K(pos_))) = rk[i_]; *(LAS u32x4*)(Kw + 64 * 128 + pos_ * 128 + 8 * (c16_ ^ GSW_Q(pos_))) = rq[i_]; } \
            _Pragma("unroll") for (int i_ = 0; i_ < 4; ++i_) { const int p_ = lt + 128 * i_, pos_ = p_ >> 3, c8_ = p_ & 7; \
                *(LAS u32x4*)(Kw + 128 * 128 + pos_ * 64 + 8 * (c8_ ^ GSW_V(pos_))) = rv[i_]; *(LAS u32x4*)(Kw + 128 * 128 + 64 * 64 + pos_ * 64 + 8 * (c8_ ^ GSW_T(pos_))) = rt[i_]; \
                *(LAS u32x4*)(Kw + 128 * 128 + 128 * 64 + pos_ * 64 + 8 * (c8_ ^ GSW_A(pos_))) = ra[i_]; } \
            { LAS float* v_ = (LAS float*)(Kw + 128 * 128 + 192 * 64); v_[lt] = rc0; v_[128 + lt] = rc1; if (lt < 4) v_[256 + lt] = rc2; } } while (0)
        if (V & 1) { for (int s = 0; s < 133; ++s) WG_BARRIER(); return; }
        if (pair == 1) { GDN_ISSUE(0); GDN_WRITE(); GDN_ISSUE(2); } else { GDN_ISSUE(1); }
        WG_BARRIER();
        for (int s = 0; s < 132; s += 2) {
            if (pair == 0) { GDN_WRITE(); if (s + 3 < 132) GDN_ISSUE(s + 3); }
            WG_BARRIER();
            if (pair == 1 && s + 2 < 132) { GDN_WRITE(); if (s + 4 < 132) GDN_ISSUE(s + 4); }
            WG_BARRIER();
        }
#undef GDN_ISSUE
#undef GDN_WRITE
#undef BL128
        return;
    }
    bf16_t* O = (V & 8) ? (bf16_t*)(KWS() + 472 * MiB) : (bf16_t*)KOUT() + (size_t)d * M_LAT * 1024;
    const auto rO = __builtin_amdgcn_make_buffer_rsrc((void*)O, (short)0, (int)((size_t)M_LAT * 1024 * 2), 0x00020000);
    if (V & 2) { for (int s = 0; s < 133; ++s) WG_BARRIER(); return; }
    f32x4 S[8];
#pragma unroll
    for (int i = 0; i < 8; ++i) S[i] = (f32x4){0.f, 0.f, 0.f, 0.f};
    WG_BARRIER();
    for (int s = 0; s < 132; ++s) {
        const bool latent = s >= 4; int ci, row0; GDN_CHUNK(s, ci, row0); (void)ci;
        const LAS bf16_t* Kp = (const LAS bf16_t*)(lds + (s & 1) * BUFB); const LAS bf16_t* Qp = Kp + 64 * 128; const LAS bf16_t* Vp = Qp + 64 * 128;
        const LAS bf16_t* Tp = Vp + 64 * 64; const LAS bf16_t* Ap = Tp + 64 * 64; const LAS float* vec = (const LAS float*)(Ap + 64 * 64);
        const int rP = 8 * (n >> 2) + (n & 3);
        const int gkP = ((n & 3) << 2) ^ (((n >> 2) & 1) * 3) ^ ((n >> 3) * 2);
        const int rX = 8 * q + (n >> 2), gkX = ((n >> 2) << 2) ^ ((q & 1) * 3) ^ ((q >> 1) * 2);
#define RD_KF(mi_, ks_) (*(const LAS bf16x8*)(Kp + (rP + 32 * ((mi_) >> 1) + 4 * ((mi_) & 1)) * 128 + 8 * ((4 * (ks_) + q) ^ gkP)))
#define RD_TF(mi_, ks_) (*(const LAS bf16x8*)(Tp + (rP + 32 * ((mi_) >> 1) + 4 * ((mi_) & 1)) * 64 + 8 * ((4 * (ks_) + q) ^ (n >> 1))))
#define RD_QF(ni_, ks_) (*(const LAS bf16x8*)(Qp + (16 * (ni_) + n) * 128 + 8 * ((4 * (ks_) + q) ^ n)))
#define RD_AF(ni_, ks_) (*(const LAS bf16x8*)(Ap + (16 * (ni_) + n) * 64 + 8 * ((4 * (ks_) + q) ^ (n >> 1))))
        bf16x8 Sb[4];
#pragma unroll
        for (int ks = 0; ks < 4; ++ks) Sb[ks] = acc_frag(S[2 * ks], S[2 * ks + 1]);
#define ILV(nm_, nd_) __builtin_amdgcn_sched_group_barrier(0x008, nm_, 0); __builtin_amdgcn_sched_group_barrier(0x100, nd_, 0);
        f32x4 kS[4]; bf16x8 kf[4][4];
#pragma unroll
        for (int ks = 0; ks < 4; ++ks)
#pragma unroll
            for (int mi = 0; mi < 4; ++mi) kf[mi][ks] = RD_KF(mi, ks);
#pragma unroll
        for (int mi = 0; mi < 4; ++mi) kS[mi] = (f32x4){0.f, 0.f, 0.f, 0.f};
        SBAR
#pragma unroll
        for (int ks = 0; ks < 4; ++ks)
#pragma unroll
            for (int mi = 0; mi < 4; ++mi) kS[mi] = mma16(kf[mi][ks], Sb[ks], kS[mi]);
        bf16x8 tf[4][2]; f32x4 eg[4], bt[4], vv[4];
#pragma unroll
        for (int mi = 0; mi < 4; ++mi) { const int p0 = 32 * (mi >> 1) + 8 * q + 4 * (mi & 1);
            eg[mi] = *(const LAS f32x4*)(vec + p0); bt[mi] = *(const LAS f32x4*)(vec + 128 + p0);
            vv[mi] = bf4f(tr4(Vp + (p0 + (n >> 2)) * 64 + 8 * ((2 * (wave & 3) + ((n & 3) >> 1)) ^ ((((n >> 3) & 1) << 1) | ((q & 1) << 2))) + 4 * (n & 1))); }
#pragma unroll
        for (int ks = 0; ks < 2; ++ks)
#pragma unroll
            for (int mi = 0; mi < 4; ++mi) tf[mi][ks] = RD_TF(mi, ks);
        ILV(1, 2) ILV(1, 2) ILV(1, 2) ILV(1, 2) ILV(1, 1) ILV(1, 1) ILV(1, 1) ILV(1, 1) ILV(1, 1) ILV(1, 1) ILV(1, 1) ILV(1, 1) ILV(1, 1) ILV(1, 1) ILV(1, 1) ILV(1, 1)
        SBAR
        f32x4 rr[4];
#pragma unroll
        for (int mi = 0; mi < 4; ++mi) rr[mi] = bt[mi] * (vv[mi] - eg[mi] * kS[mi]);
        const bf16x8 rb[2] = {acc_frag(rr[0], rr[1]), acc_frag(rr[2], rr[3])};
        f32x4 vn[4];
#pragma unroll
        for (int mi = 0; mi < 4; ++mi) vn[mi] = (f32x4){0.f, 0.f, 0.f, 0.f};
#pragma unroll
        for (int ks = 0; ks < 2; ++ks)
#pragma unroll
            for (int mi = 0; mi < 4; ++mi) vn[mi] = mma16(tf[mi][ks], rb[ks], vn[mi]);
        bf16x8 ktr[8][2]; f32x4 ed[4];
#pragma unroll
        for (int mi = 0; mi < 4; ++mi) ed[mi] = *(const LAS f32x4*)(vec + 64 + 32 * (mi >> 1) + 8 * q + 4 * (mi & 1));
        const float egl = vec[256];
#pragma unroll
        for (int ks = 0; ks < 2; ++ks)
#pragma unroll
            for (int mt = 0; mt < 8; ++mt) { const LAS bf16_t* p = Kp + (32 * ks + rX) * 128 + 8 * ((4 * (mt >> 1) + (n & 3)) ^ gkX) + 4 * (mt & 1);
                const bf16x4 a = tr4(p), b = tr4(p + 4 * 128); ktr[mt][ks] = (bf16x8){a[0], a[1], a[2], a[3], b[0], b[1], b[2], b[3]}; }
        ILV(1, 5) ILV(1, 5) ILV(1, 5) ILV(1, 5) ILV(1, 5) ILV(1, 5) ILV(1, 5) ILV(1, 5)
        SBAR
        f32x4 vp[4];
#pragma unroll
        for (int mi = 0; mi < 4; ++mi) vp[mi] = vn[mi] * ed[mi];
        const bf16x8 vpb[2] = {acc_frag(vp[0], vp[1]), acc_frag(vp[2], vp[3])};
#pragma unroll
        for (int mt = 0; mt < 8; ++mt) {
#pragma unroll
            for (int e = 0; e < 4; ++e) { float t = S[mt][e] * egl; asm volatile("" : "+v"(t)); S[mt][e] = t; } }
#pragma unroll
        for (int ks = 0; ks < 2; ++ks)
#pragma unroll
            for (int mt = 0; mt < 8; ++mt) S[mt] = mma16(ktr[mt][ks], vpb[ks], S[mt]);
        f32x4 qT[4], oT[4]; float ev[4]; bf16x8 qf[4][4];
#pragma unroll
        for (int ks = 0; ks < 4; ++ks)
#pragma unroll
            for (int ni = 0; ni < 4; ++ni) qf[ni][ks] = RD_QF(ni, ks);
#pragma unroll
        for (int ni = 0; ni < 4; ++ni) ev[ni] = vec[192 + 16 * ni + n];
        ILV(1, 2) ILV(1, 2) ILV(1, 2) ILV(1, 2) ILV(1, 1) ILV(1, 1) ILV(1, 1) ILV(1, 1) ILV(1, 1) ILV(1, 1) ILV(1, 1) ILV(1, 1) ILV(1, 1) ILV(1, 1) ILV(1, 1) ILV(1, 1)
        SBAR
#pragma unroll
        for (int ni = 0; ni < 4; ++ni) { qT[ni] = (f32x4){0.f, 0.f, 0.f, 0.f}; oT[ni] = (f32x4){0.f, 0.f, 0.f, 0.f}; }
#pragma unroll
        for (int ks = 0; ks < 4; ++ks)
#pragma unroll
            for (int ni = 0; ni < 4; ++ni) qT[ni] = mma16(Sb[ks], qf[ni][ks], qT[ni]);
        const bf16x8 vb[2] = {acc_frag(vn[0], vn[1]), acc_frag(vn[2], vn[3])};
        bf16x8 af[4][2];
#pragma unroll
        for (int ks = 0; ks < 2; ++ks)
#pragma unroll
            for (int ni = 0; ni < 4; ++ni) af[ni][ks] = RD_AF(ni, ks);
        ILV(2, 1) ILV(2, 1) ILV(2, 1) ILV(2, 1) ILV(2, 1) ILV(2, 1) ILV(2, 1) ILV(2, 1)
        SBAR
#pragma unroll
        for (int ks = 0; ks < 2; ++ks)
#pragma unroll
            for (int ni = 0; ni < 4; ++ni) oT[ni] = mma16(vb[ks], af[ni][ks], oT[ni]);
        SBAR
        if (latent) {
#pragma unroll
            for (int p = 0; p < 2; ++p) {
                const f32x4 A = oT[2 * p] + qT[2 * p] * ev[2 * p], B = oT[2 * p + 1] + qT[2 * p + 1] * ev[2 * p + 1]; float o[8];
#pragma unroll
                for (int e = 0; e < 4; ++e) { const float ae = A[e], be = B[e];
                    const auto r = __builtin_amdgcn_permlane16_swap(__float_as_uint(ae), __float_as_uint(be), false, false);
                    o[e] = __uint_as_float(r[0]); o[4 + e] = __uint_as_float(r[1]); }
                const int pos = 16 * (2 * p + (q & 1)) + n;
                if (V & 8) { const size_t orow = (size_t)row0 + (d ? 63 - pos : pos); *(u32x4*)(O + ((orow * 1024 + 128 * h + dv0 + 8 * (q >> 1)) & 0xffffff)) = pack8(o); }
                else __builtin_amdgcn_raw_buffer_store_b128(__builtin_bit_cast(decltype(__builtin_amdgcn_raw_buffer_load_b128(rO, 0, 0, 0)), pack8(o)), rO, ((d ? 63 - pos : pos) * 1024 + 128 * h + dv0 + 8 * (q >> 1)) * 2, row0 * 2048, 0); }
        }
#undef ILV
        SBAR
        WG_BARRIER();
    }
#undef GDN_CHUNK
#undef RD_KF
#undef RD_TF
#undef RD_QF
#undef RD_AF
}

constexpr int XP8 = 520;
__device__ __forceinline__ void ssd_diag_phase(LAS unsigned char* lds) {
    const int tid = threadIdx.x, lane = tid & 63, wave = tid >> 6, n = lane & 15, q = lane >> 4;
    const bf16_t* XBC = (const bf16_t*)(KWS() + WS_XBC); const float* SM = (const float*)(KWS() + WS_SMALL); bf16_t* Y = (bf16_t*)(KWS() + WS_Y);
    LAS bf16_t* Cp = (LAS bf16_t*)lds;
    LAS bf16_t* Bp = Cp + 64 * KP;
    LAS bf16_t* Xp = Bp + 64 * KP;
    LAS float* CBs = (LAS float*)(Xp + 64 * XP8);
    LAS float* vecs = CBs + 64 * 68;
    u32x4 pb[2], pc[2], px[8]; float pdf = 0.f, pdb = 0.f;
#define DIAG_ISSUE(unit_) do { const int ci_ = (unit_) >> 2, grp_ = (unit_) & 3, row0_ = ci_ * 64, hh_ = 8 * grp_ + wave; \
        _Pragma("unroll") for (int i_ = 0; i_ < 2; ++i_) { const int pc_ = tid + 512 * i_, pos_ = pc_ >> 4, c16_ = pc_ & 15; const bf16_t* g_ = XBC + (size_t)(row0_ + pos_) * XBC_LD + 2048 + 128 * grp_ + 8 * c16_; pb[i_] = *(const u32x4*)g_; pc[i_] = *(const u32x4*)(g_ + 512); } \
        _Pragma("unroll") for (int i_ = 0; i_ < 8; ++i_) { const int pc_ = tid + 512 * i_, pos_ = pc_ >> 6, c64_ = pc_ & 63; px[i_] = *(const u32x4*)(XBC + (size_t)(row0_ + pos_) * XBC_LD + 512 * grp_ + 8 * c64_); } \
        pdf = SM[(size_t)(row0_ + lane) * SMALL_LD + 32 + hh_]; pdb = SM[(size_t)(row0_ + lane) * SMALL_LD + 64 + hh_]; } while (0)
    int unit = blockIdx.x;
    if (unit < NCH_LAT * 4) DIAG_ISSUE(unit);
    for (; unit < NCH_LAT * 4; unit += gridDim.x) {
        const int ci = unit >> 2, grp = unit & 3, row0 = ci * 64, hh = 8 * grp + wave;
        __syncthreads();
#pragma unroll
        for (int i = 0; i < 2; ++i) { const int pc_ = tid + 512 * i, pos = pc_ >> 4, c16 = pc_ & 15; *(LAS u32x4*)(Bp + pos * KP + 8 * c16) = pb[i]; *(LAS u32x4*)(Cp + pos * KP + 8 * c16) = pc[i]; }
#pragma unroll
        for (int i = 0; i < 8; ++i) { const int pc_ = tid + 512 * i, pos = pc_ >> 6, c64 = pc_ & 63; *(LAS u32x4*)(Xp + pos * XP8 + 8 * c64) = px[i]; }
        {
            const float a_f = -expf(KIN(I_SALOG)[hh]), a_b = -expf(KIN(I_SALOG)[32 + hh]);
            const float dtf = pdf, dtb = pdb;
            float af = dtf * a_f, ab = dtb * a_b;
#pragma unroll
            for (int o = 1; o < 64; o <<= 1) { const float t = __shfl_up(af, o); if (lane >= o) af += t; const float u = __shfl_down(ab, o); if (lane + o < 64) ab += u; }
            LAS float* v = vecs + wave * 256; v[lane] = af; v[64 + lane] = ab; v[128 + lane] = dtf; v[192 + lane] = dtb; }
        if (unit + (int)gridDim.x < NCH_LAT * 4) DIAG_ISSUE(unit + gridDim.x);
        __syncthreads();
        for (int t = wave * 2; t < wave * 2 + 2; ++t) { const int mi = t >> 2, ni = t & 3; f32x4 c = (f32x4){0.f, 0.f, 0.f, 0.f};
#pragma unroll
            for (int ks = 0; ks < 4; ++ks) c = mma16(frag_std(Cp, KP, 16 * mi, 32 * ks, lane), frag_std(Bp, KP, 16 * ni, 32 * ks, lane), c);
#pragma unroll
            for (int r = 0; r < 4; ++r) CBs[(16 * mi + 4 * q + r) * 68 + 16 * ni + n] = c[r]; }
        __syncthreads();
        const LAS float* v = vecs + wave * 256; const float Dh = KIN(I_SD)[hh];
        bf16x8 xa[4][2];
#pragma unroll
        for (int pt = 0; pt < 4; ++pt)
#pragma unroll
            for (int ks = 0; ks < 2; ++ks) xa[pt][ks] = frag_tr_std(Xp, XP8, 32 * ks, 64 * wave + 16 * pt, lane);
#pragma unroll
        for (int mi = 0; mi < 4; ++mi) {
            const int i = 16 * mi + n; const float af_i = v[i], ab_i = v[64 + i], dd_i = v[128 + i] + v[192 + i];
            f32x4 yT[4];
#pragma unroll
            for (int pt = 0; pt < 4; ++pt) yT[pt] = (f32x4){0.f, 0.f, 0.f, 0.f};
#pragma unroll
            for (int ks = 0; ks < 2; ++ks) { const int j0 = 32 * ks + 8 * q; float m[8];
#pragma unroll
                for (int hf = 0; hf < 2; ++hf) { const f32x4 cb = *(const LAS f32x4*)(CBs + i * 68 + j0 + 4 * hf), afj = *(const LAS f32x4*)(v + j0 + 4 * hf), abj = *(const LAS f32x4*)(v + 64 + j0 + 4 * hf),
                        dfj = *(const LAS f32x4*)(v + 128 + j0 + 4 * hf), dbj = *(const LAS f32x4*)(v + 192 + j0 + 4 * hf);
#pragma unroll
                    for (int e = 0; e < 4; ++e) { const int j = j0 + 4 * hf + e; const bool lo = j < i;
                        const float arg = lo ? (af_i - afj[e]) : (ab_i - abj[e]); const float w = lo ? dfj[e] : dbj[e];
                        m[4 * hf + e] = cb[e] * ((j == i) ? dd_i : __expf(arg) * w); } }
                const bf16x8 Mb = __builtin_bit_cast(bf16x8, pack8(m));
#pragma unroll
                for (int pt = 0; pt < 4; ++pt) yT[pt] = mma16(xa[pt][ks], Mb, yT[pt]); }
#pragma unroll
            for (int p = 0; p < 2; ++p) {
                const f32x4 A = yT[2 * p] + unpack4(*(const LAS u32x2*)(Xp + i * XP8 + 64 * wave + 16 * (2 * p) + 4 * q)) * Dh, B = yT[2 * p + 1] + unpack4(*(const LAS u32x2*)(Xp + i * XP8 + 64 * wave + 16 * (2 * p + 1) + 4 * q)) * Dh; float o[8];
#pragma unroll
                for (int e = 0; e < 4; ++e) { const float ae = A[e], be = B[e];
                    const auto r = __builtin_amdgcn_permlane16_swap(__float_as_uint(ae), __float_as_uint(be), false, false);
                    o[e] = __uint_as_float(r[0]); o[4 + e] = __uint_as_float(r[1]); }
                *(u32x4*)(Y + (size_t)(row0 + i) * 2048 + 64 * hh + 16 * (2 * p + (q & 1)) + 8 * (q >> 1)) = pack8(o); }
        }
    }
#undef DIAG_ISSUE
}

constexpr int XH = 40;
template <int V> __device__ __forceinline__ void ssd_scan_phase(LAS unsigned char* lds) {
    if (blockIdx.x >= NB * 32 * 2) return;
    const int tid = threadIdx.x, lane = tid & 63, wave = __builtin_amdgcn_readfirstlane(tid >> 6), n = lane & 15, q = lane >> 4;
    const int pr = (blockIdx.x & 7) * 2 + ((blockIdx.x >> 3) >> 4), wi = (blockIdx.x >> 3) & 15;
    const int b = pr >> 2, grp = pr & 3, hh = 8 * grp + (wi >> 1), ph = wi & 1;
    constexpr int DIRB = (2 * 64 * 128 + 64 * XH) * 2 + 512, BUFB = 2 * DIRB;
#define SSD_ROW0(s_, dd_) (((s_) < 4) ? (M_LAT + CTXL * b + 64 * ((dd_) ? 3 - (s_) : (s_))) : (SEQ * b + 64 * ((dd_) ? 127 - ((s_) - 4) : ((s_) - 4))))
    if (wave >= 4) {
        const int pair = (wave - 4) >> 1, sdd = (wave - 4) & 1;
        const auto rX = __builtin_amdgcn_make_buffer_rsrc((void*)(KWS() + WS_XBC), (short)0, (int)((size_t)M_ALL * XBC_LD * 2), 0x00020000);
        const auto rS = __builtin_amdgcn_make_buffer_rsrc((void*)(KWS() + WS_SMALL), (short)0, (int)((size_t)M_ALL * SMALL_LD * 4), 0x00020000);
        const float a_sd = -expf(KIN(I_SALOG)[sdd * 32 + hh]);
        const int vcb = ((sdd ? 3 - (lane >> 4) : (lane >> 4)) * XBC_LD + 8 * (lane & 15)) * 2, vx = ((sdd ? 15 - (lane >> 2) : (lane >> 2)) * XBC_LD + 8 * (lane & 3)) * 2, vd = (sdd ? 63 - lane : lane) * SMALL_LD * 4;
        u32x4 rc[16], rb[16], rx[4]; float rdt = 0.f;
        LAS bf16_t* Cs = (LAS bf16_t*)(lds + (1 - pair) * BUFB + sdd * DIRB);
#define BL128(r_, v_, s_) __builtin_bit_cast(u32x4, __builtin_amdgcn_raw_buffer_load_b128(r_, v_, s_, 0))
#define SSD_ISSUE_CB(s_) do { const int row0_ = SSD_ROW0(s_, sdd); \
            _Pragma("unroll") for (int i_ = 0; i_ < 16; ++i_) { const int so_ = ((row0_ + (sdd ? 60 - 4 * i_ : 4 * i_)) * XBC_LD + 2048 + 128 * grp) * 2; rb[i_] = BL128(rX, vcb, so_); rc[i_] = BL128(rX, vcb, so_ + 1024); } } while (0)
#define SSD_ISSUE_X(s_) do { const int row0_ = SSD_ROW0(s_, sdd); \
            _Pragma("unroll") for (int i_ = 0; i_ < 4; ++i_) { const int so_ = ((row0_ + (sdd ? 48 - 16 * i_ : 16 * i_)) * XBC_LD + 64 * hh + 32 * ph) * 2; rx[i_] = BL128(rX, vx, so_); } \
            rdt = __builtin_bit_cast(float, __builtin_amdgcn_raw_buffer_load_b32(rS, vd, (row0_ * SMALL_LD + 32 + 32 * sdd + hh) * 4, 0)); } while (0)
#define SSD_WRITE_CB() do { \
            _Pragma("unroll") for (int i_ = 0; i_ < 16; ++i_) { const int pc_ = lane + 64 * i_, pos_ = pc_ >> 4, c16_ = pc_ & 15; *(LAS u32x4*)(Cs + pos_ * 128 + 8 * (c16_ ^ (pos_ & 15))) = rc[i_]; *(LAS u32x4*)(Cs + 64 * 128 + pos_ * 128 + 8 * (c16_ ^ ((pos_ & 3) << 2))) = rb[i_]; } } while (0)
#define SSD_WRITE_X() do { \
            { LAS float* eas_ = (LAS float*)(Cs + 128 * 128 + 64 * XH); float ac_ = rdt * a_sd; \
                  \
                ac_ += DPP0(ac_, 0x111); ac_ += DPP0(ac_, 0x112); ac_ += DPP0(ac_, 0x114); ac_ += DPP0(ac_, 0x118); \
                { const float t0_ = __shfl(ac_, 15), t1_ = __shfl(ac_, 31), t2_ = __shfl(ac_, 47); ac_ += (lane >= 16 ? t0_ : 0.f) + (lane >= 32 ? t1_ : 0.f) + (lane >= 48 ? t2_ : 0.f); } \
                const float al_ = __shfl(ac_, 63); const float wl_ = __expf(al_ - ac_) * rdt; eas_[lane] = __expf(ac_); \
                  \
                _Pragma("unroll") for (int i_ = 0; i_ < 4; ++i_) { const int pc_ = lane + 64 * i_; const float w_ = __shfl(wl_, pc_ >> 2); float f_[8]; unpack8(rx[i_], f_); \
                    _Pragma("unroll") for (int e_ = 0; e_ < 8; ++e_) f_[e_] *= w_; \
                    *(LAS u32x4*)(Cs + 128 * 128 + (pc_ >> 2) * XH + 8 * (pc_ & 3)) = pack8(f_); } } } while (0)
#define DPP0(v_, ctrl_) __builtin_bit_cast(float, __builtin_amdgcn_update_dpp(0, __builtin_bit_cast(int, v_), ctrl_, 0xf, 0xf, false))
        if (V & 1) { for (int s = 0; s < 133; ++s) WG_BARRIER(); return; }
        if (pair == 1) { SSD_ISSUE_CB(0); SSD_ISSUE_X(0); SSD_WRITE_CB(); SSD_WRITE_X(); SSD_ISSUE_CB(2); SSD_ISSUE_X(2); } else { SSD_ISSUE_CB(1); SSD_ISSUE_X(1); }
        WG_BARRIER();
        for (int s = 0; s < 132; s += 2) {
            if (pair == 0) { SSD_WRITE_CB(); SSD_WRITE_X(); if (s + 3 < 132) { SSD_ISSUE_CB(s + 3); SSD_ISSUE_X(s + 3); } }
            WG_BARRIER();
            if (pair == 1 && s + 2 < 132) { SSD_WRITE_CB(); SSD_WRITE_X(); if (s + 4 < 132) { SSD_ISSUE_CB(s + 4); SSD_ISSUE_X(s + 4); } }
            WG_BARRIER();
        }
#undef DPP0
#undef SSD_ISSUE_CB
#undef SSD_ISSUE_X
#undef SSD_WRITE_CB
#undef SSD_WRITE_X
#undef BL128
        return;
    }
    const int d = (wave >> 1) & 1, pl = 16 * (wave & 1), pcol = 64 * hh + 32 * ph + pl;
    bf16_t* Y = (V & 8) ? (bf16_t*)(KWS() + WS_TA) : (bf16_t*)(KWS() + WS_Y);
    const auto rY = __builtin_amdgcn_make_buffer_rsrc((void*)Y, (short)0, (int)((size_t)M_LAT * 2048 * 2), 0x00020000);
    if (V & 2) { for (int s = 0; s < 133; ++s) WG_BARRIER(); return; }
    f32x4 hs[8];
#pragma unroll
    for (int i = 0; i < 8; ++i) hs[i] = (f32x4){0.f, 0.f, 0.f, 0.f};
    WG_BARRIER();
    for (int s = 0; s < 132; ++s) {
        const bool latent = s >= 4; const int row0 = SSD_ROW0(s, d);
        u32x4 yl[2] = {};
#define SSD_YVOFF(p_) ((((d ? 63 - (16 * (2 * (p_) + (q & 1)) + n) : (16 * (2 * (p_) + (q & 1)) + n))) * 2048 + pcol + 8 * (q >> 1)) * 2)
        if (latent && !(V & 4) && !(V & 16)) {
#pragma unroll
            for (int p = 0; p < 2; ++p) yl[p] = __builtin_bit_cast(u32x4, __builtin_amdgcn_raw_buffer_load_b128(rY, SSD_YVOFF(p), row0 * 4096, 0));
        }
        const LAS bf16_t* Cp = (const LAS bf16_t*)(lds + (s & 1) * BUFB + d * DIRB); const LAS bf16_t* Bp = Cp + 64 * 128; const LAS bf16_t* Xp = Bp + 64 * 128;
        const LAS float* ea = (const LAS float*)(Xp + 64 * XH);
        bf16x8 hb[4];
#pragma unroll
        for (int ks = 0; ks < 4; ++ks) hb[ks] = acc_frag(hs[2 * ks], hs[2 * ks + 1]);
        bf16x8 btr[8][2]; bf16x8 xb[2];
#pragma unroll
        for (int ks = 0; ks < 2; ++ks)
#pragma unroll
          for (int mt = 0; mt < 8; ++mt) { const LAS bf16_t* p = Bp + (32 * ks + 8 * q + (n >> 2)) * 128 + 8 * (4 * ((mt >> 1) ^ (n >> 2)) + (n & 3)) + 4 * (mt & 1);
              const bf16x4 a = tr4(p), b = tr4(p + 4 * 128); btr[mt][ks] = (bf16x8){a[0], a[1], a[2], a[3], b[0], b[1], b[2], b[3]}; }
#pragma unroll
        for (int ks = 0; ks < 2; ++ks) { const LAS bf16_t* p = Xp + (32 * ks + 8 * q + (n >> 2)) * XH + pl + 4 * (n & 3);
            const bf16x4 x0 = tr4(p), x1 = tr4(p + 4 * XH); xb[ks] = (bf16x8){x0[0], x0[1], x0[2], x0[3], x1[0], x1[1], x1[2], x1[3]}; }
        const float eal = ea[63];
        SBAR
#pragma unroll
        for (int mt = 0; mt < 8; ++mt) {
#pragma unroll
            for (int e = 0; e < 4; ++e) { float t = hs[mt][e] * eal; asm volatile("" : "+v"(t)); hs[mt][e] = t; } }
#pragma unroll
        for (int ks = 0; ks < 2; ++ks)
#pragma unroll
            for (int mt = 0; mt < 8; ++mt) hs[mt] = mma16(btr[mt][ks], xb[ks], hs[mt]);
        bf16x8 cf[4][4]; f32x4 yT[4]; float eai[4];
#pragma unroll
        for (int ks = 0; ks < 4; ++ks)
#pragma unroll
            for (int ni = 0; ni < 4; ++ni) cf[ni][ks] = *(const LAS bf16x8*)(Cp + (16 * ni + n) * 128 + 8 * ((4 * ks + q) ^ n));
#pragma unroll
        for (int ni = 0; ni < 4; ++ni) eai[ni] = ea[16 * ni + n];
#define ILV(nm_, nd_) __builtin_amdgcn_sched_group_barrier(0x008, nm_, 0); __builtin_amdgcn_sched_group_barrier(0x100, nd_, 0);
        ILV(1, 2) ILV(1, 2) ILV(1, 2) ILV(1, 2) ILV(1, 1) ILV(1, 1) ILV(1, 1) ILV(1, 1) ILV(1, 1) ILV(1, 1) ILV(1, 1) ILV(1, 1) ILV(1, 1) ILV(1, 1) ILV(1, 1) ILV(1, 1)
#undef ILV
        SBAR
#pragma unroll
        for (int ni = 0; ni < 4; ++ni) yT[ni] = (f32x4){0.f, 0.f, 0.f, 0.f};
#pragma unroll
        for (int ks = 0; ks < 4; ++ks)
#pragma unroll
            for (int ni = 0; ni < 4; ++ni) yT[ni] = mma16(hb[ks], cf[ni][ks], yT[ni]);
        SBAR
        if (latent && !(V & 4)) {
            asm volatile("s_waitcnt vmcnt(0)" ::: "memory");
#pragma unroll
            for (int p = 0; p < 2; ++p) { const f32x4 A = yT[2 * p] * eai[2 * p], B = yT[2 * p + 1] * eai[2 * p + 1];
                float o[8]; unpack8(yl[p], o);
#pragma unroll
                for (int e = 0; e < 4; ++e) {
                    const float ae = A[e], be = B[e];
                    const auto r = __builtin_amdgcn_permlane16_swap(__float_as_uint(ae), __float_as_uint(be), false, false);
                    o[e] += __uint_as_float(r[0]); o[4 + e] += __uint_as_float(r[1]); }
                if (!(V & 16)) __builtin_amdgcn_raw_buffer_store_b128(__builtin_bit_cast(decltype(__builtin_amdgcn_raw_buffer_load_b128(rY, 0, 0, 0)), pack8(o)), rY, SSD_YVOFF(p), row0 * 4096, 0); else asm volatile("" :: "v"(o[0]), "v"(o[7])); }
            if (s == 67) asm volatile("s_waitcnt vmcnt(0)" ::: "memory");
        }
        SBAR
        WG_BARRIER();
    }
#undef SSD_YVOFF
#undef SSD_ROW0
}
#undef SBAR

__device__ __forceinline__ void ostat_phase(int first_block) {
    if ((int)blockIdx.x < first_block) return;
    const int lane = threadIdx.x & 63, wave = threadIdx.x >> 6; const int gw = ((int)blockIdx.x - first_block) * 8 + wave, NGW = ((int)gridDim.x - first_block) * 8;
    const bf16_t* of = (const bf16_t*)KOUT(); const bf16_t* ob = of + (size_t)M_LAT * 1024; float* ost = (float*)(KWS() + WS_OST);
    for (int bt = gw; bt < M_LAT / 4; bt += NGW) { const int per = 0, i0 = 4 * bt; (void)per;
        u32x4 x0[4], x1[4], y0[4], y1[4];
#pragma unroll
        for (int r = 0; r < 4; ++r) { const size_t o = (size_t)(i0 + r) * 1024 + 16 * lane; x0[r] = *(const u32x4*)(of + o); x1[r] = *(const u32x4*)(of + o + 8); y0[r] = *(const u32x4*)(ob + o); y1[r] = *(const u32x4*)(ob + o + 8); }
#pragma unroll
        for (int r = 0; r < 4; ++r) { float a0[8], a1[8], b0[8], b1[8]; unpack8(x0[r], a0); unpack8(x1[r], a1); unpack8(y0[r], b0); unpack8(y1[r], b1);
            float s = 0.f;
#pragma unroll
            for (int e = 0; e < 8; ++e) { const float u = a0[e] + b0[e], v = a1[e] + b1[e]; s += u * u + v * v; }
            s += __shfl_xor(s, 1); s += __shfl_xor(s, 2); s += __shfl_xor(s, 4);
            if ((lane & 7) == 0) ost[(size_t)(i0 + r) * 8 + (lane >> 3)] = rsqrtf(s * (1.f / 128.f) + EPS); }
    }
}
__device__ __forceinline__ void ynorm_phase(const Args& a) {
    const int lane = threadIdx.x & 63, wave = threadIdx.x >> 6; const int gw = blockIdx.x * 8 + wave, NGW = gridDim.x * 8;
    const float* ps = (const float*)(KWS() + WS_PS); float* rat = (float*)(KWS() + WS_RAT);
    for (int row = gw; row < M_LAT; row += NGW) {
        float s = ps[(size_t)row * 64 + lane];
        s += __shfl_xor(s, 1); s += __shfl_xor(s, 2); s += __shfl_xor(s, 4); s += __shfl_xor(s, 8);
        const float r = rsqrtf(s * (1.f / 512.f) + EPS), rn = __shfl(r, (lane + 16) & 63);
        if ((lane & 15) == 0) rat[(size_t)row * 4 + (lane >> 4)] = (lane < 48) ? r / rn : r;
    }
}
__device__ __forceinline__ void fnorm_phase(const Args& a) {
    const int lane = threadIdx.x & 63, wave = threadIdx.x >> 6; const int gw = blockIdx.x * 8 + wave, NGW = gridDim.x * 8;
    const bf16_t* P = (const bf16_t*)(KWS() + WS_P); bf16_t* h1 = (bf16_t*)(KWS() + WS_H1); const float* mod = (const float*)(KWS() + WS_MOD); bf16_t* F = (bf16_t*)(KWS() + WS_F); const float* X = KIN(I_X);
    const int per = M_LAT / NGW;
    const int b = (gw * per) / SEQ;
    f32x4 sc[4], sh[4];
#pragma unroll
    for (int j = 0; j < 4; ++j) { const int c = 4 * lane + 256 * j; const f32x4 w = *(const f32x4*)(KIN(I_N2W) + c), s2 = *(const f32x4*)(mod + b * 6144 + 4096 + c);
        sc[j] = w * (s2 + 1.0f); sh[j] = *(const f32x4*)(mod + b * 6144 + 3072 + c); }
    for (int i0 = 0; i0 < per; i0 += 4) {
        f32x4 v[4][4]; u32x2 pw[4][4];
#pragma unroll
        for (int r = 0; r < 4; ++r) { const size_t row = gw * per + i0 + r;
#pragma unroll
            for (int j = 0; j < 4; ++j) { v[r][j] = *(const f32x4*)(X + row * 1024 + 4 * lane + 256 * j); pw[r][j] = *(const u32x2*)(P + row * 1024 + 4 * lane + 256 * j); } }
#pragma unroll
        for (int r = 0; r < 4; ++r) { const size_t row = gw * per + i0 + r; float ss = 0.f;
#pragma unroll
            for (int j = 0; j < 4; ++j) { v[r][j] = v[r][j] + (f32x4){bflo(pw[r][j].x), bfhi(pw[r][j].x), bflo(pw[r][j].y), bfhi(pw[r][j].y)};
                ss += (v[r][j][0] * v[r][j][0] + v[r][j][1] * v[r][j][1]) + (v[r][j][2] * v[r][j][2] + v[r][j][3] * v[r][j][3]); }
            const float rs = rsqrtf(wave_sum(ss) * (1.f / 1024.f) + EPS);
#pragma unroll
            for (int j = 0; j < 4; ++j) { const f32x4 o = v[r][j] * rs * sc[j] + sh[j];
                u32x2 w; w.x = cvt_pk_bf16(o[0], o[1]); w.y = cvt_pk_bf16(o[2], o[3]); *(u32x2*)(F + row * 1024 + 4 * lane + 256 * j) = w;
                u32x2 hw; hw.x = cvt_pk_bf16(v[r][j][0], v[r][j][1]); hw.y = cvt_pk_bf16(v[r][j][2], v[r][j][3]); *(u32x2*)(h1 + row * 1024 + 4 * lane + 256 * j) = hw; } }
    }
}
__device__ __forceinline__ void final_phase(const Args& a) {
    const int lane = threadIdx.x & 63, wave = threadIdx.x >> 6; const int gw = blockIdx.x * 8 + wave, NGW = gridDim.x * 8, per = M_LAT / NGW;
    float* out = KOUT(); const bf16_t* h1 = (const bf16_t*)(KWS() + WS_H1); const bf16_t* P = (const bf16_t*)(KWS() + WS_P);
    f32x4 wv[4];
#pragma unroll
    for (int j = 0; j < 4; ++j) wv[j] = *(const f32x4*)(KIN(I_NFW) + 4 * lane + 256 * j);
    for (int i0 = 0; i0 < per; i0 += 4) {
        u32x2 hw[4][4], pw[4][4];
#pragma unroll
        for (int r = 0; r < 4; ++r) { const size_t row = gw * per + i0 + r;
#pragma unroll
            for (int j = 0; j < 4; ++j) { hw[r][j] = *(const u32x2*)(h1 + row * 1024 + 4 * lane + 256 * j); pw[r][j] = *(const u32x2*)(P + row * 1024 + 4 * lane + 256 * j); } }
#pragma unroll
        for (int r = 0; r < 4; ++r) { const size_t row = gw * per + i0 + r; float ss = 0.f; f32x4 v[4];
#pragma unroll
            for (int j = 0; j < 4; ++j) { v[j] = (f32x4){bflo(hw[r][j].x), bfhi(hw[r][j].x), bflo(hw[r][j].y), bfhi(hw[r][j].y)} + (f32x4){bflo(pw[r][j].x), bfhi(pw[r][j].x), bflo(pw[r][j].y), bfhi(pw[r][j].y)};
                ss += (v[j][0] * v[j][0] + v[j][1] * v[j][1]) + (v[j][2] * v[j][2] + v[j][3] * v[j][3]); }
            const float rs = rsqrtf(wave_sum(ss) * (1.f / 1024.f) + EPS);
#pragma unroll
            for (int j = 0; j < 4; ++j) *(f32x4*)(out + row * 1024 + 4 * lane + 256 * j) = v[j] * rs * wv[j]; }
    }
}

__global__ void __launch_bounds__(512, 2) fwd_kernel(Args a) {
    extern __shared__ __attribute__((aligned(16))) unsigned char lds_raw[];
    LAS unsigned char* lds = (LAS unsigned char*)lds_raw;
    cg::grid_group grid = cg::this_grid();
    const int lo = a.ph_lo, hi = a.ph_hi, G = gridDim.x, bx = blockIdx.x;
    unsigned char* ws = KWS(); (void)ws;
    volatile LAS unsigned* bst = (volatile LAS unsigned*)(lds + LDS_BYTES - 64);
    if (threadIdx.x < 2) bst[threadIdx.x] = 0u;
    __syncthreads();
    XcdBarrier xbar = xcd_barrier_post((unsigned*)(ws + WS_CTL), bst);
    if (lo > 1000) grid.sync();
#define IN(k) (lo <= (k) && (k) < hi)
#define SEAM(k) do { if (IN(k) && IN((k) + 1)) { xcd_barrier(xbar); } } while (0)
    using namespace pg8;
    if (IN(0)) p0_prologue(a, lds);
    SEAM(0);
    if (IN(1)) p1_norm_mod(a);
    SEAM(1);
    if (IN(2)) {
        Gemm g{(const bf16_t*)(ws + WS_A), (const bf16_t*)(ws + WS_W1A), M_ALL, N1A, 1024}; StaticOrder S; S.init(M_ALL, N1A, G, bx);
        EpiConv E{(bf16_t*)(ws + WS_QKV), QKV_LD, KIN(I_GCW), KIN(I_GCB), 12, (float*)(ws + WS_SMALL), (const float*)(ws + WS_PAR), (LAS float*)(lds + XL_OFF)};
        gemm_phase<EpiConv, StaticOrder, true, true>(lds, g, S, E); }
    SEAM(2);
    if (IN(3)) gdn_prep_phase<0>(lds);
    SEAM(3);
    if (IN(4)) gdn_scan_phase<0>(lds);
    SEAM(4);
    if (IN(5)) {
        Gemm g{(const bf16_t*)(ws + WS_A), (const bf16_t*)(ws + WS_W1B), M_ALL, N1B, 1024}; StaticOrder S; S.init(M_ALL, N1B, G, bx);
        EpiConv E{(bf16_t*)(ws + WS_XBC), XBC_LD, KIN(I_SCW), KIN(I_SCB), 12, nullptr, nullptr, (LAS float*)(lds + XL_OFF)};
        gemm_phase<EpiConv, StaticOrder, true, true>(lds, g, S, E);
        ostat_phase((M_ALL / 256) * (N1B / 256) - 6 * 256); }
    SEAM(5);
    if (IN(6)) ssd_diag_phase(lds);
    SEAM(6);
    if (IN(7)) ssd_scan_phase<0>(lds);
    SEAM(7);
    if (IN(8)) ;
    if (IN(9)) {
        Gemm g{(const bf16_t*)(ws + WS_A), (const bf16_t*)(ws + WS_WZ), M_LAT, NZ, 1024}; StaticOrder S; S.init(M_LAT, NZ, G, bx);
        EpiZ E{(bf16_t*)KOUT(), (const bf16_t*)KOUT() + (size_t)M_LAT * 1024, (const float*)(ws + WS_OST), KIN(I_GNW), (bf16_t*)(ws + WS_Y), (float*)(ws + WS_PS), (bf16_t*)(ws + WS_GATES)};
        gemm_phase<EpiZ, StaticOrder, true, true>(lds, g, S, E); }
    SEAM(9);
    if (IN(10)) ynorm_phase(a);
    if (IN(11)) {
        Gemm g{(const bf16_t*)KOUT(), (const bf16_t*)(ws + WS_WBG), M_LAT, 1024, 1024}; StaticOrder S; S.init(M_LAT, 1024, G, bx);
        EpiBR<0> E{(const bf16_t*)(ws + WS_GATES), (bf16_t*)(ws + WS_M1), nullptr, nullptr};
        gemm_phase<EpiBR<0>, StaticOrder, true, true>(lds, g, S, E); }
    SEAM(11);
    if (IN(12)) {
        Gemm g{(const bf16_t*)(ws + WS_Y), (const bf16_t*)(ws + WS_WBS), M_LAT, 1024, 2048}; StaticOrder S; S.init(M_LAT, 1024, G, bx);
        EpiBR<1> E{(const bf16_t*)(ws + WS_GATES), (bf16_t*)(ws + WS_M1), (bf16_t*)(ws + WS_A), (const float*)(ws + WS_RAT)};
        gemm_phase<EpiBR<1>, StaticOrder, true, true>(lds, g, S, E); }
    SEAM(12);
    if (IN(13)) {
        Gemm g{(const bf16_t*)(ws + WS_A), (const bf16_t*)(ws + WS_WO), M_LAT, 1024, 1024}; StaticOrder S; S.init(M_LAT, 1024, G, bx);
        EpiP E{(bf16_t*)(ws + WS_P), (const float*)(ws + WS_MOD) + 2048};
        gemm_phase<EpiP, StaticOrder, true, true>(lds, g, S, E); }
    SEAM(13);
    if (IN(14)) fnorm_phase(a);
    SEAM(14);
    if (IN(15)) {
        Gemm g{(const bf16_t*)(ws + WS_F), (const bf16_t*)(ws + WS_WF1), M_LAT, NF1, 1024}; StaticOrder S; S.init(M_LAT, NF1, G, bx);
        EpiFF1 E{(bf16_t*)(ws + WS_ACT)};
        gemm_phase<EpiFF1, StaticOrder, true, true>(lds, g, S, E); }
    SEAM(15);
    if (IN(16)) {
        Gemm g{(const bf16_t*)(ws + WS_ACT), (const bf16_t*)(ws + WS_WF2), M_LAT, 1024, DFF}; StaticOrder S; S.init(M_LAT, 1024, G, bx);
        EpiP E{(bf16_t*)(ws + WS_P), (const float*)(ws + WS_MOD) + 5120};
        gemm_phase<EpiP, StaticOrder, true, true>(lds, g, S, E); }
    SEAM(16);
    if (IN(17)) final_phase(a);
#undef IN
#undef SEAM
}

extern "C" void kernel_launch(void* const* d_in, const int* in_sizes, int n_in, void* d_out, int out_size, void* d_ws, size_t ws_size, hipStream_t stream) {
    static int grid = 0;
    if (grid == 0) {
        int dev = 0, cus = 0, per_cu = 0;
        if (hipGetDevice(&dev) != hipSuccess || hipDeviceGetAttribute(&cus, hipDeviceAttributeMultiprocessorCount, dev) != hipSuccess) { fprintf(stderr, "kernel_launch: device query failed\n"); grid = -1; return; }
        if (hipFuncSetAttribute((const void*)fwd_kernel, hipFuncAttributeMaxDynamicSharedMemorySize, LDS_BYTES) != hipSuccess) { fprintf(stderr, "kernel_launch: hipFuncSetAttribute(%d) failed\n", LDS_BYTES); grid = -1; return; }
        if (hipOccupancyMaxActiveBlocksPerMultiprocessor(&per_cu, (const void*)fwd_kernel, 512, LDS_BYTES) != hipSuccess || per_cu < 1) { fprintf(stderr, "kernel_launch: occupancy query says %d\n", per_cu); per_cu = 1; }
        (void)hipGetLastError();
        grid = 256;
        if (cus < 256) { fprintf(stderr, "kernel_launch: this kernel needs 256 CUs (found %d)\n", cus); grid = -1; return; }
        fprintf(stderr, "kernel_launch: cus %d per_cu %d ws %zu n_in %d\n", cus, per_cu, ws_size, n_in);
        if (ws_size < WS_END || n_in != 26) { fprintf(stderr, "kernel_launch: unexpected ws_size/n_in\n"); }
    }
    if (grid < 0) return;
    if (hipMemsetAsync((char*)d_ws + WS_CTL, 0, 64 * 1024, stream) != hipSuccess) { fprintf(stderr, "kernel_launch: memset failed\n"); return; }
    Args a{};
    for (int i = 0; i < 26; ++i) a.in[i] = (const float*)d_in[i];
    a.out = (float*)d_out; a.ws = (unsigned char*)d_ws;
#if MK_PER_PHASE
    for (int ph = 0; ph <= 17; ++ph) { a.ph_lo = ph; a.ph_hi = ph + 1; hipLaunchKernelGGL(fwd_kernel, dim3(grid), dim3(512), LDS_BYTES, stream, a); }
#else
    a.ph_lo = 0; a.ph_hi = 18;
    void* args[] = {&a};
    hipError_t e = hipLaunchCooperativeKernel((void*)fwd_kernel, dim3(grid), dim3(512), args, LDS_BYTES, stream);
    if (e != hipSuccess) fprintf(stderr, "cooperative launch failed: %s (grid %d)\n", hipGetErrorString(e), grid);
#endif
}
```

Baseline: 2.613 ms.

## Overlap ctx xBC GEMM with GDN scan, add nontemporal loads, DPP scans

Moves the context-token part of the SSM xBC projection GEMM onto idle blocks during the GDN scan phase, writing into a staging buffer that is copied into place later. It also splits the weight conversion so part runs after the first GEMM. Streaming activations are loaded and stored with nontemporal hints. Wave prefix sums switch from shuffles to DPP row ops. Softplus uses fast log/exp, and scalar state-decay multiplies are vectorised. The aim is to shorten the critical path and cut cache pollution, at the cost of an extra copy, changed load balance and slightly lower-precision softplus.

```diff
diff --git a/kernel.hip b/kernel.hip
--- a/kernel.hip
+++ b/kernel.hip
@@ -50,6 +50,7 @@
 constexpr size_t WS_QKV = WS_BIG;
 constexpr size_t WS_XBC = WS_BIG;
 constexpr size_t WS_TA = 338 * MiB;
+constexpr size_t WS_XCT = 470 * MiB;
 constexpr size_t WS_Y = 384 * MiB;
 constexpr size_t WS_GATES = 140 * MiB;
 constexpr size_t WS_M1 = 268 * MiB;
@@ -71,7 +72,7 @@
 __device__ __forceinline__ bf16_t f2bf(float f) { return (bf16_t)(cvt_pk_bf16(f, 0.f) & 0xffffu); }
 __device__ __forceinline__ float sigmoidf_(float x) { return __builtin_amdgcn_rcpf(1.f + __expf(-x)); }
 __device__ __forceinline__ float siluf_(float x) { return x * __builtin_amdgcn_rcpf(1.f + __expf(-x)); }
-__device__ __forceinline__ float softplusf_(float x) { return fmaxf(x, 0.f) + log1pf(expf(-fabsf(x))); }
+__device__ __forceinline__ float softplusf_(float x) { return fmaxf(x, 0.f) + __logf(1.f + __expf(-fabsf(x))); }
 __device__ __forceinline__ float wave_sum(float v) {
 #pragma unroll
     for (int o = 1; o < 64; o <<= 1) v += __shfl_xor(v, o);
@@ -337,7 +338,7 @@
                 for (int hf = 0; hf < 2; ++hf) {
                     u32x4 a[4], b[4]; float rs[4];
 #pragma unroll
-                    for (int m = 0; m < 4; ++m) { const size_t row = row0 + hf * HALF + m * 16; a[m] = *(const u32x4*)(of + row * 1024 + c0); b[m] = *(const u32x4*)(ob + row * 1024 + c0); rs[m] = ost[row * 8 + head]; }
+                    for (int m = 0; m < 4; ++m) { const size_t row = row0 + hf * HALF + m * 16; a[m] = __builtin_nontemporal_load((const u32x4*)(of + row * 1024 + c0)); b[m] = __builtin_nontemporal_load((const u32x4*)(ob + row * 1024 + c0)); rs[m] = ost[row * 8 + head]; }
 #pragma unroll
                     for (int m = 0; m < 4; ++m) { const size_t row = row0 + hf * HALF + m * 16;
                         float z[8], fa[8], fb[8], o[8]; acc8(acc, hf, bj, m, z); unpack8(a[m], fa); unpack8(b[m], fb);
@@ -352,7 +353,7 @@
                 const int c0 = (u.pn - 4) * BM + 128 * bj + 32 * wc + 8 * fq;
                 u32x4 a[8];
 #pragma unroll
-                for (int g = 0; g < 8; ++g) { const size_t row = row0 + (g >> 2) * HALF + (g & 3) * 16; a[g] = *(const u32x4*)(y + row * 2048 + c0); }
+                for (int g = 0; g < 8; ++g) { const size_t row = row0 + (g >> 2) * HALF + (g & 3) * 16; a[g] = __builtin_nontemporal_load((const u32x4*)(y + row * 2048 + c0)); }
 #pragma unroll
                 for (int g = 0; g < 8; ++g) { const size_t row = row0 + (g >> 2) * HALF + (g & 3) * 16;
                     float z[8], fa[8], o[8]; acc8(acc, g >> 2, bj, g & 3, z); unpack8(a[g], fa);
@@ -401,7 +402,7 @@
             for (int hf = 0; hf < 2; ++hf) {
                 u32x4 gv[4], av[4];
 #pragma unroll
-                for (int m = 0; m < 4; ++m) { const size_t row = row0 + hf * HALF + m * 16; gv[m] = *(const u32x4*)(gates + row * 2048 + (SECOND ? 1024 : 0) + c0); if (SECOND) av[m] = *(const u32x4*)(m1 + row * 1024 + c0); }
+                for (int m = 0; m < 4; ++m) { const size_t row = row0 + hf * HALF + m * 16; gv[m] = __builtin_nontemporal_load((const u32x4*)(gates + row * 2048 + (SECOND ? 1024 : 0) + c0)); if (SECOND) av[m] = __builtin_nontemporal_load((const u32x4*)(m1 + row * 1024 + c0)); }
 #pragma unroll
                 for (int m = 0; m < 4; ++m) { const size_t row = row0 + hf * HALF + m * 16;
                     float p[8], gg[8], o[8]; acc8(acc, hf, bj, m, p); unpack8(gv[m], gg);
@@ -594,7 +595,7 @@
 __device__ __forceinline__ void transpose_item(const float* W, int Nsrc, int K, int src_c0, bf16_t* WT, int dst_r0, LAS float* scr, int kb, int lane, const float* kscale = nullptr) {
     const int k0 = 64 * kb;
 #pragma unroll 8
-    for (int i = 0; i < 32; ++i) { const int kk = 2 * i + (lane >> 5); scr[kk * 33 + (lane & 31)] = W[(size_t)(k0 + kk) * Nsrc + src_c0 + (lane & 31)] * (kscale ? kscale[k0 + kk] : 1.0f); }
+    for (int i = 0; i < 32; ++i) { const int kk = 2 * i + (lane >> 5); scr[kk * 33 + (lane & 31)] = __builtin_nontemporal_load(W + (size_t)(k0 + kk) * Nsrc + src_c0 + (lane & 31)) * (kscale ? kscale[k0 + kk] : 1.0f); }
     LDS_WAIT(); asm volatile("" ::: "memory");
     const int c = lane & 7;
 #pragma unroll
@@ -611,6 +612,7 @@
     return true;
 }
 constexpr int N_ITEMS_W1A = 16 * ((3072 + 32 + 64) / 32);
+constexpr int N_ITEMS_W1B_END = N_ITEMS_W1A + 16 * (3072 / 32);
 constexpr int N_ITEMS_ALL = 16 * (D_IN / 32) + 16 * 32 + 32 * 32 + 16 * 32 + 16 * (NF1 / 32) + 44 * 32;
 __device__ __forceinline__ void weight_convert(LAS unsigned char* lds, int item_lo, int item_hi, int gw, int NGW) {
     const int lane = threadIdx.x & 63, wave = threadIdx.x >> 6; unsigned char* ws = KWS();
@@ -652,7 +654,7 @@
         for (int k0 = 128 * wave; k0 < 128 * wave + 128; k0 += 32) {
             float wv[32];
 #pragma unroll
-            for (int j = 0; j < 32; ++j) wv[j] = aw[(size_t)(k0 + j) * 6144 + col];
+            for (int j = 0; j < 32; ++j) wv[j] = __builtin_nontemporal_load(aw + (size_t)(k0 + j) * 6144 + col);
 #pragma unroll
             for (int j = 0; j < 32; ++j)
 #pragma unroll
@@ -687,7 +689,7 @@
 #pragma unroll
         for (int i = 0; i < 4; ++i)
 #pragma unroll
-            for (int j = 0; j < 4; ++j) v[i][j] = *(const f32x4*)(src + (size_t)i * 1024 + 4 * lane + 256 * j);
+            for (int j = 0; j < 4; ++j) v[i][j] = __builtin_nontemporal_load((const f32x4*)(src + (size_t)i * 1024 + 4 * lane + 256 * j));
         f32x4 sc[4], sh[4];
 #pragma unroll
         for (int j = 0; j < 4; ++j) { const int c = 4 * lane + 256 * j; const f32x4 w = *(const f32x4*)(KIN(I_N1W) + c), s1 = *(const f32x4*)(mod + r * 6144 + 1024 + c);
@@ -747,8 +749,13 @@
           *(LAS u32x4*)(Qs + row * KP + 16 * seg) = wq0; *(LAS u32x4*)(Qs + row * KP + 16 * seg + 8) = wq1;
           *(LAS u32x4*)(Ks + row * KP + 16 * seg) = wk0; *(LAS u32x4*)(Ks + row * KP + 16 * seg + 8) = wk1; }
         if (wave < 2) { const int d = wave; float g = pg;
-#pragma unroll
-            for (int o = 1; o < 64; o <<= 1) { const float t = __shfl_up(g, o); if (lane >= o) g += t; }
+            {
+#define DPPZ(v_, ctrl_) __builtin_bit_cast(float, __builtin_amdgcn_update_dpp(0, __builtin_bit_cast(int, v_), ctrl_, 0xf, 0xf, false))
+                g += DPPZ(g, 0x111); g += DPPZ(g, 0x112); g += DPPZ(g, 0x114); g += DPPZ(g, 0x118);
+                const float t0 = __shfl(g, 15), t1 = __shfl(g, 31), t2 = __shfl(g, 47);
+                g += (lane >= 16 ? t0 : 0.f) + (lane >= 32 ? t1 : 0.f) + (lane >= 48 ? t2 : 0.f);
+#undef DPPZ
+            }
             gcs[d * 64 + lane] = g; bts[d * 64 + lane] = pb; gsave = g; bsave = pb; }
         if (unit + (int)gridDim.x < NCH * 8) PREP_ISSUE(unit + gridDim.x);
         __syncthreads();
@@ -849,9 +856,23 @@
 
 #define SBAR __builtin_amdgcn_sched_barrier(0);
 #define WG_BARRIER() do { asm volatile("s_waitcnt lgkmcnt(0)" ::: "memory"); __builtin_amdgcn_s_barrier(); asm volatile("" ::: "memory"); } while (0)
+struct CtxOrder { int c, n;
+    __device__ __forceinline__ bool next(int i, pg8::Unit& u) const { const int L = i * n + c; if (L >= 4 * (N1B / 256)) return false; u.pm = M_LAT / 256 + L / (N1B / 256); u.pn = L % (N1B / 256); return true; }
+    __device__ __forceinline__ void a_ready(const pg8::Unit&) const {}
+    __device__ __forceinline__ void done(const pg8::Unit&) const {}
+};
 template <int V> __device__ __forceinline__ void gdn_scan_phase(LAS unsigned char* lds) {
     if (blockIdx.x >= NB * 8 * 2 * 2) {
-        if (V == 0) weight_convert(lds, N_ITEMS_W1A, N_ITEMS_ALL, (blockIdx.x - NB * 8 * 2 * 2) * 8 + (threadIdx.x >> 6), (gridDim.x - NB * 8 * 2 * 2) * 8);
+        if (V == 0) {
+            const int ci_ = (int)blockIdx.x - NB * 8 * 2 * 2, ni_ = (int)gridDim.x - NB * 8 * 2 * 2;
+            {
+                unsigned char* ws = KWS();
+                pg8::Gemm g{(const bf16_t*)(ws + WS_A), (const bf16_t*)(ws + WS_W1B), M_ALL, N1B, 1024}; CtxOrder S{ci_, ni_};
+                EpiConv E{(bf16_t*)(ws + WS_XCT) - (size_t)M_LAT * XBC_LD, XBC_LD, KIN(I_SCW), KIN(I_SCB), 12, nullptr, nullptr, (LAS float*)(lds + XL_OFF)};
+                pg8::gemm_phase<EpiConv, CtxOrder, true, true>(lds, g, S, E); }
+            __syncthreads();
+            weight_convert(lds, N_ITEMS_W1B_END, N_ITEMS_ALL, ci_ * 8 + (threadIdx.x >> 6), ni_ * 8);
+        }
         return; }
     const int tid = threadIdx.x, lane = tid & 63, wave = __builtin_amdgcn_readfirstlane(tid >> 6), n = lane & 15, q = lane >> 4;
     const int unit = (blockIdx.x & 7) * 8 + ((blockIdx.x >> 3) >> 1), half = (blockIdx.x >> 3) & 1;
@@ -972,9 +993,7 @@
         for (int mi = 0; mi < 4; ++mi) vp[mi] = vn[mi] * ed[mi];
         const bf16x8 vpb[2] = {acc_frag(vp[0], vp[1]), acc_frag(vp[2], vp[3])};
 #pragma unroll
-        for (int mt = 0; mt < 8; ++mt) {
-#pragma unroll
-            for (int e = 0; e < 4; ++e) { float t = S[mt][e] * egl; asm volatile("" : "+v"(t)); S[mt][e] = t; } }
+        for (int mt = 0; mt < 8; ++mt) S[mt] = S[mt] * egl;
 #pragma unroll
         for (int ks = 0; ks < 2; ++ks)
 #pragma unroll
@@ -1057,8 +1076,15 @@
             const float a_f = -expf(KIN(I_SALOG)[hh]), a_b = -expf(KIN(I_SALOG)[32 + hh]);
             const float dtf = pdf, dtb = pdb;
             float af = dtf * a_f, ab = dtb * a_b;
-#pragma unroll
-            for (int o = 1; o < 64; o <<= 1) { const float t = __shfl_up(af, o); if (lane >= o) af += t; const float u = __shfl_down(ab, o); if (lane + o < 64) ab += u; }
+            {
+#define DPPZ(v_, ctrl_) __builtin_bit_cast(float, __builtin_amdgcn_update_dpp(0, __builtin_bit_cast(int, v_), ctrl_, 0xf, 0xf, false))
+              af += DPPZ(af, 0x111); af += DPPZ(af, 0x112); af += DPPZ(af, 0x114); af += DPPZ(af, 0x118);
+              ab += DPPZ(ab, 0x101); ab += DPPZ(ab, 0x102); ab += DPPZ(ab, 0x104); ab += DPPZ(ab, 0x108);
+              const float f0 = __shfl(af, 15), f1 = __shfl(af, 31), f2 = __shfl(af, 47), b1 = __shfl(ab, 16), b2 = __shfl(ab, 32), b3 = __shfl(ab, 48);
+              af += (lane >= 16 ? f0 : 0.f) + (lane >= 32 ? f1 : 0.f) + (lane >= 48 ? f2 : 0.f);
+              ab += (lane < 48 ? b3 : 0.f) + (lane < 32 ? b2 : 0.f) + (lane < 16 ? b1 : 0.f);
+#undef DPPZ
+            }
             LAS float* v = vecs + wave * 256; v[lane] = af; v[64 + lane] = ab; v[128 + lane] = dtf; v[192 + lane] = dtb; }
         if (unit + (int)gridDim.x < NCH_LAT * 4) DIAG_ISSUE(unit + gridDim.x);
         __syncthreads();
@@ -1086,9 +1112,11 @@
                 for (int hf = 0; hf < 2; ++hf) { const f32x4 cb = *(const LAS f32x4*)(CBs + i * 68 + j0 + 4 * hf), afj = *(const LAS f32x4*)(v + j0 + 4 * hf), abj = *(const LAS f32x4*)(v + 64 + j0 + 4 * hf),
                         dfj = *(const LAS f32x4*)(v + 128 + j0 + 4 * hf), dbj = *(const LAS f32x4*)(v + 192 + j0 + 4 * hf);
 #pragma unroll
-                    for (int e = 0; e < 4; ++e) { const int j = j0 + 4 * hf + e; const bool lo = j < i;
+                    for (int e = 0; e < 4; ++e) { const int j = j0 + 4 * hf + e;
+                        const bool all_lo = 32 * ks + 31 < 16 * mi, all_hi = 32 * ks > 16 * mi + 15;
+                        const bool lo = all_lo ? true : (all_hi ? false : (j < i)), dg = (all_lo || all_hi) ? false : (j == i);
                         const float arg = lo ? (af_i - afj[e]) : (ab_i - abj[e]); const float w = lo ? dfj[e] : dbj[e];
-                        m[4 * hf + e] = cb[e] * ((j == i) ? dd_i : __expf(arg) * w); } }
+                        m[4 * hf + e] = cb[e] * (dg ? dd_i : __expf(arg) * w); } }
                 const bf16x8 Mb = __builtin_bit_cast(bf16x8, pack8(m));
 #pragma unroll
                 for (int pt = 0; pt < 4; ++pt) yT[pt] = mma16(xa[pt][ks], Mb, yT[pt]); }
@@ -1125,7 +1153,7 @@
 #define SSD_ISSUE_CB(s_) do { const int row0_ = SSD_ROW0(s_, sdd); \
             _Pragma("unroll") for (int i_ = 0; i_ < 16; ++i_) { const int so_ = ((row0_ + (sdd ? 60 - 4 * i_ : 4 * i_)) * XBC_LD + 2048 + 128 * grp) * 2; rb[i_] = BL128(rX, vcb, so_); rc[i_] = BL128(rX, vcb, so_ + 1024); } } while (0)
 #define SSD_ISSUE_X(s_) do { const int row0_ = SSD_ROW0(s_, sdd); \
-            _Pragma("unroll") for (int i_ = 0; i_ < 4; ++i_) { const int so_ = ((row0_ + (sdd ? 48 - 16 * i_ : 16 * i_)) * XBC_LD + 64 * hh + 32 * ph) * 2; rx[i_] = BL128(rX, vx, so_); } \
+            _Pragma("unroll") for (int i_ = 0; i_ < 4; ++i_) { const int so_ = ((row0_ + (sdd ? 48 - 16 * i_ : 16 * i_)) * XBC_LD + 64 * hh + 32 * ph) * 2; rx[i_] = __builtin_bit_cast(u32x4, __builtin_amdgcn_raw_buffer_load_b128(rX, vx, so_, 2)); }   \
             rdt = __builtin_bit_cast(float, __builtin_amdgcn_raw_buffer_load_b32(rS, vd, (row0_ * SMALL_LD + 32 + 32 * sdd + hh) * 4, 0)); } while (0)
 #define SSD_WRITE_CB() do { \
             _Pragma("unroll") for (int i_ = 0; i_ < 16; ++i_) { const int pc_ = lane + 64 * i_, pos_ = pc_ >> 4, c16_ = pc_ & 15; *(LAS u32x4*)(Cs + pos_ * 128 + 8 * (c16_ ^ (pos_ & 15))) = rc[i_]; *(LAS u32x4*)(Cs + 64 * 128 + pos_ * 128 + 8 * (c16_ ^ ((pos_ & 3) << 2))) = rb[i_]; } } while (0)
@@ -1190,9 +1218,7 @@
         const float eal = ea[63];
         SBAR
 #pragma unroll
-        for (int mt = 0; mt < 8; ++mt) {
-#pragma unroll
-            for (int e = 0; e < 4; ++e) { float t = hs[mt][e] * eal; asm volatile("" : "+v"(t)); hs[mt][e] = t; } }
+        for (int mt = 0; mt < 8; ++mt) hs[mt] = hs[mt] * eal;
 #pragma unroll
         for (int ks = 0; ks < 2; ++ks)
 #pragma unroll
@@ -1243,7 +1269,7 @@
     for (int bt = gw; bt < M_LAT / 4; bt += NGW) { const int per = 0, i0 = 4 * bt; (void)per;
         u32x4 x0[4], x1[4], y0[4], y1[4];
 #pragma unroll
-        for (int r = 0; r < 4; ++r) { const size_t o = (size_t)(i0 + r) * 1024 + 16 * lane; x0[r] = *(const u32x4*)(of + o); x1[r] = *(const u32x4*)(of + o + 8); y0[r] = *(const u32x4*)(ob + o); y1[r] = *(const u32x4*)(ob + o + 8); }
+        for (int r = 0; r < 4; ++r) { const size_t o = (size_t)(i0 + r) * 1024 + 16 * lane; x0[r] = __builtin_nontemporal_load((const u32x4*)(of + o)); x1[r] = __builtin_nontemporal_load((const u32x4*)(of + o + 8)); y0[r] = __builtin_nontemporal_load((const u32x4*)(ob + o)); y1[r] = __builtin_nontemporal_load((const u32x4*)(ob + o + 8)); }
 #pragma unroll
         for (int r = 0; r < 4; ++r) { float a0[8], a1[8], b0[8], b1[8]; unpack8(x0[r], a0); unpack8(x1[r], a1); unpack8(y0[r], b0); unpack8(y1[r], b1);
             float s = 0.f;
@@ -1277,7 +1303,7 @@
 #pragma unroll
         for (int r = 0; r < 4; ++r) { const size_t row = gw * per + i0 + r;
 #pragma unroll
-            for (int j = 0; j < 4; ++j) { v[r][j] = *(const f32x4*)(X + row * 1024 + 4 * lane + 256 * j); pw[r][j] = *(const u32x2*)(P + row * 1024 + 4 * lane + 256 * j); } }
+            for (int j = 0; j < 4; ++j) { v[r][j] = __builtin_nontemporal_load((const f32x4*)(X + row * 1024 + 4 * lane + 256 * j)); pw[r][j] = __builtin_nontemporal_load((const u32x2*)(P + row * 1024 + 4 * lane + 256 * j)); } }
 #pragma unroll
         for (int r = 0; r < 4; ++r) { const size_t row = gw * per + i0 + r; float ss = 0.f;
 #pragma unroll
@@ -1287,7 +1313,7 @@
 #pragma unroll
             for (int j = 0; j < 4; ++j) { const f32x4 o = v[r][j] * rs * sc[j] + sh[j];
                 u32x2 w; w.x = cvt_pk_bf16(o[0], o[1]); w.y = cvt_pk_bf16(o[2], o[3]); *(u32x2*)(F + row * 1024 + 4 * lane + 256 * j) = w;
-                u32x2 hw; hw.x = cvt_pk_bf16(v[r][j][0], v[r][j][1]); hw.y = cvt_pk_bf16(v[r][j][2], v[r][j][3]); *(u32x2*)(h1 + row * 1024 + 4 * lane + 256 * j) = hw; } }
+                u32x2 hw; hw.x = cvt_pk_bf16(v[r][j][0], v[r][j][1]); hw.y = cvt_pk_bf16(v[r][j][2], v[r][j][3]); __builtin_nontemporal_store(hw, (u32x2*)(h1 + row * 1024 + 4 * lane + 256 * j)); } }
     }
 }
 __device__ __forceinline__ void final_phase(const Args& a) {
@@ -1301,7 +1327,7 @@
 #pragma unroll
         for (int r = 0; r < 4; ++r) { const size_t row = gw * per + i0 + r;
 #pragma unroll
-            for (int j = 0; j < 4; ++j) { hw[r][j] = *(const u32x2*)(h1 + row * 1024 + 4 * lane + 256 * j); pw[r][j] = *(const u32x2*)(P + row * 1024 + 4 * lane + 256 * j); } }
+            for (int j = 0; j < 4; ++j) { hw[r][j] = __builtin_nontemporal_load((const u32x2*)(h1 + row * 1024 + 4 * lane + 256 * j)); pw[r][j] = __builtin_nontemporal_load((const u32x2*)(P + row * 1024 + 4 * lane + 256 * j)); } }
 #pragma unroll
         for (int r = 0; r < 4; ++r) { const size_t row = gw * per + i0 + r; float ss = 0.f; f32x4 v[4];
 #pragma unroll
@@ -1309,7 +1335,7 @@
                 ss += (v[j][0] * v[j][0] + v[j][1] * v[j][1]) + (v[j][2] * v[j][2] + v[j][3] * v[j][3]); }
             const float rs = rsqrtf(wave_sum(ss) * (1.f / 1024.f) + EPS);
 #pragma unroll
-            for (int j = 0; j < 4; ++j) *(f32x4*)(out + row * 1024 + 4 * lane + 256 * j) = v[j] * rs * wv[j]; }
+            for (int j = 0; j < 4; ++j) __builtin_nontemporal_store(v[j] * rs * wv[j], (f32x4*)(out + row * 1024 + 4 * lane + 256 * j)); }
     }
 }
 
@@ -1334,17 +1360,20 @@
     if (IN(2)) {
         Gemm g{(const bf16_t*)(ws + WS_A), (const bf16_t*)(ws + WS_W1A), M_ALL, N1A, 1024}; StaticOrder S; S.init(M_ALL, N1A, G, bx);
         EpiConv E{(bf16_t*)(ws + WS_QKV), QKV_LD, KIN(I_GCW), KIN(I_GCB), 12, (float*)(ws + WS_SMALL), (const float*)(ws + WS_PAR), (LAS float*)(lds + XL_OFF)};
-        gemm_phase<EpiConv, StaticOrder, true, true>(lds, g, S, E); }
+        gemm_phase<EpiConv, StaticOrder, true, true>(lds, g, S, E);
+        if ((int)bx >= 180) { __syncthreads(); weight_convert(lds, N_ITEMS_W1A, N_ITEMS_W1B_END, ((int)bx - 180) * 8 + (threadIdx.x >> 6), (G - 180) * 8); } }
     SEAM(2);
     if (IN(3)) gdn_prep_phase<0>(lds);
     SEAM(3);
     if (IN(4)) gdn_scan_phase<0>(lds);
     SEAM(4);
     if (IN(5)) {
-        Gemm g{(const bf16_t*)(ws + WS_A), (const bf16_t*)(ws + WS_W1B), M_ALL, N1B, 1024}; StaticOrder S; S.init(M_ALL, N1B, G, bx);
+        Gemm g{(const bf16_t*)(ws + WS_A), (const bf16_t*)(ws + WS_W1B), M_LAT, N1B, 1024}; StaticOrder S; S.init(M_LAT, N1B, G, bx);
         EpiConv E{(bf16_t*)(ws + WS_XBC), XBC_LD, KIN(I_SCW), KIN(I_SCB), 12, nullptr, nullptr, (LAS float*)(lds + XL_OFF)};
         gemm_phase<EpiConv, StaticOrder, true, true>(lds, g, S, E);
-        ostat_phase((M_ALL / 256) * (N1B / 256) - 6 * 256); }
+        { const u32x4* src = (const u32x4*)(ws + WS_XCT); u32x4* dst = (u32x4*)((bf16_t*)(ws + WS_XBC) + (size_t)M_LAT * XBC_LD);
+          for (int i = (int)bx * 512 + (int)threadIdx.x; i < CTXL * NB * XBC_LD * 2 / 16; i += G * 512) dst[i] = src[i]; }
+        ostat_phase(0); }
     SEAM(5);
     if (IN(6)) ssd_diag_phase(lds);
     SEAM(6);
```

Measured after the change: 2.533 ms, median of 2. -3.1%, faster.
